# Kernel optimization log

Hardware: AMD Instinct MI355X
Metric: run time of the kernel (lower is better)

The kernel has to match this reference:

```python
"""One inference step of a hybrid diffusion / flow-matching backbone (2 trunk layers).

Layer 0 (even): adaLN-modulated input -> single combined input projection whose columns are
partitioned between a Hyena order-2 gated bidirectional long convolution (512 channels) and
multi-head latent attention (4 heads, low-rank KV, decoupled 2-D axial rotary key); outputs
concatenated -> one output projection -> DeepNorm post-LayerNorm; then squared-ReLU MLP.
Layer 1 (odd): grouped FNet mixing (real part of the 2-D DFT over (positions, 128-channel group))
-> linear map -> DeepNorm post-LayerNorm; then squared-ReLU MLP.

Inputs:
  x_prompt       (BATCH, SEQ, D_MODEL)            context tokens of new requests (group i)
  x_sample       (DEC_BATCH, DEC_SEQ, D_MODEL)    noisy latent tokens (group ii), grid width GRID_W
  cache_l0_ckv   (DEC_BATCH, PAST_LEN, KV_LORA)   cached RMS-normalised compressed context KV (layer 0)
  cache_l0_krope (DEC_BATCH, PAST_LEN, QK_ROPE)   cached context decoupled rotary key (no position)
  c              (DEC_BATCH, D_MODEL)             conditioning vectors of the latent requests
  c_ctx          (D_MODEL,)                       learned context modulation vector
  followed by the weights.
Outputs (tuple):
  y_prompt (BATCH, SEQ, D_MODEL), y_sample (DEC_BATCH, DEC_SEQ, D_MODEL),
  ctx_ckv (BATCH, SEQ, KV_LORA), ctx_krope (BATCH, SEQ, QK_ROPE)
"""
import math
import jax, jax.numpy as jnp
from jax import lax

D_MODEL = 1024
BATCH = 16
SEQ = 256
DEPTH = 2
DEC_BATCH = 2
DEC_SEQ = 4096
PAST_LEN = 256

GRID_W = 64
HY_CH = D_MODEL // 2
FILT_BANDS = 16
FILT_EMB = 1 + 2 * FILT_BANDS
FILT_ORDER = 64
FAST_DECAY_PCT = 0.3
SLOW_DECAY_PCT = 1.5
DECAY_TARGET = 1e-2
MAX_DECAY = math.log(DECAY_TARGET) / FAST_DECAY_PCT
MIN_DECAY = math.log(DECAY_TARGET) / SLOW_DECAY_PCT
SHORT_CONV = 3
MLA_HEADS = 4
QK_NOPE = 128
QK_ROPE = 64
V_HEAD = 128
Q_LORA = D_MODEL // 4
KV_LORA = D_MODEL // 8
ROPE_THETA = 10000.0
Q_BLOCK = 128
FN_GROUPS = 8
FN_GROUP_CH = D_MODEL // FN_GROUPS
D_FF = 4 * D_MODEL
ALPHA = (2 * DEPTH) ** 0.25
BETA = (8 * DEPTH) ** -0.25
LN_EPS = 1e-5
RMS_EPS = 1e-6
W_IN0 = 3 * HY_CH + Q_LORA + KV_LORA + QK_ROPE
MIX_OUT0 = HY_CH + MLA_HEADS * V_HEAD


def layer_norm_plain(x):
    xf = x.astype(jnp.float32)
    mu = jnp.mean(xf, axis=-1, keepdims=True)
    var = jnp.mean(jnp.square(xf - mu), axis=-1, keepdims=True)
    return (xf - mu) * lax.rsqrt(var + LN_EPS)


def layer_norm(x, g, b):
    y = layer_norm_plain(x) * g.astype(jnp.float32) + b.astype(jnp.float32)
    return y.astype(x.dtype)


def rms_norm(x, g):
    xf = x.astype(jnp.float32)
    y = xf * lax.rsqrt(jnp.mean(jnp.square(xf), axis=-1, keepdims=True) + RMS_EPS)
    return (y * g.astype(jnp.float32)).astype(x.dtype)


def modulation(cond, w, b):
    m = jax.nn.silu(cond) @ w + b
    return jnp.split(m[:, None, :], 6, axis=-1)


def adaln(x, shift, scale):
    return (layer_norm_plain(x) * (1.0 + scale.astype(jnp.float32)) + shift.astype(jnp.float32)).astype(x.dtype)


def post_residual(x, out, gate, g, b):
    return layer_norm(ALPHA * x + gate * out, g, b)


def short_conv3(x, w, b):
    xp = jnp.pad(x, ((0, 0), (1, 1), (0, 0)))
    return xp[:, :-2] * w[0] + xp[:, 1:-1] * w[1] + xp[:, 2:] * w[2] + b


def hyena_filters(L, w1, b1, freq, w2, b2, w3):
    f32 = jnp.float32
    t = jnp.linspace(0.0, 1.0, L, dtype=f32)[:, None]
    w_ang = 2.0 * math.pi * jnp.arange(L, dtype=f32) / L
    bands = jnp.linspace(1e-4, FILT_BANDS - 1, FILT_BANDS, dtype=f32)
    ang = w_ang[:, None] * bands[None, :]
    z = jnp.concatenate([t, jnp.cos(ang), -jnp.sin(ang)], axis=-1)
    fr = freq.astype(f32)
    h = jnp.sin(fr * (z @ w1.astype(f32) + b1.astype(f32)))
    h = jnp.sin(fr * (h @ w2.astype(f32) + b2.astype(f32)))
    h = h @ w3.astype(f32)
    deltas = jnp.abs(jnp.linspace(MIN_DECAY, MAX_DECAY, HY_CH, dtype=f32))
    decay = jnp.exp(-t * deltas[None, :])
    h = h.reshape(L, 2, HY_CH) * decay[:, None, :]
    h = h / jnp.sum(jnp.abs(h), axis=(0, 1), keepdims=True)
    return h[:, 0], h[:, 1]


def long_conv_bidir(u, h_fwd, h_bwd, skip):
    L = u.shape[1]
    uf = u.astype(jnp.float32)
    k = jnp.concatenate([h_fwd, jnp.zeros((1, HY_CH), jnp.float32), h_bwd[1:][::-1]], axis=0)
    U = jnp.fft.rfft(uf, n=2 * L, axis=1)
    K = jnp.fft.rfft(k, n=2 * L, axis=0)
    y = jnp.fft.irfft(U * K[None], n=2 * L, axis=1)[:, :L]
    return y + uf * skip.astype(jnp.float32)


def hyena_mixer(p, conv_w, conv_b, hf_w1, hf_b1, hf_freq, hf_w2, hf_b2, hf_w3, hf_skip):
    L = p.shape[1]
    p = short_conv3(p, conv_w, conv_b)
    x0, x1, v = jnp.split(p, 3, axis=-1)
    h_fwd, h_bwd = hyena_filters(L, hf_w1, hf_b1, hf_freq, hf_w2, hf_b2, hf_w3)
    v = long_conv_bidir(v * x1, h_fwd, h_bwd, hf_skip).astype(p.dtype)
    return v * x0


def grid_rope_tables(L):
    rows = L // GRID_W
    f32 = jnp.float32
    row = jnp.repeat(jnp.arange(rows, dtype=f32), GRID_W)
    col = jnp.tile(jnp.arange(GRID_W, dtype=f32), rows)
    half = QK_ROPE // 2
    inv = 1.0 / (ROPE_THETA ** (jnp.arange(0, half, 2, dtype=f32) / half))
    ar = row[:, None] * inv[None, :]
    ac = col[:, None] * inv[None, :]
    ang = jnp.stack([ar, ar, ac, ac], axis=1).reshape(L, QK_ROPE)
    return jnp.cos(ang), jnp.sin(ang)


def apply_rope(x, cos, sin):
    xs = x.reshape(x.shape[:-1] + (2, 2, QK_ROPE // 4))
    x1, x2 = xs[..., 0, :], xs[..., 1, :]
    rot = jnp.stack([-x2, x1], axis=-2).reshape(x.shape)
    return (x * cos + rot * sin).astype(x.dtype)


def block_attention(q, k, v):
    b, lq, h, dk = q.shape
    nb = lq // Q_BLOCK
    scale = 1.0 / math.sqrt(dk)
    qb = q.reshape(b, nb, Q_BLOCK, h, dk).transpose(1, 0, 2, 3, 4)

    def attend(q_blk):
        s = jnp.einsum('bqhd,bkhd->bhqk', q_blk, k).astype(jnp.float32) * scale
        p = jax.nn.softmax(s, axis=-1)
        return jnp.einsum('bhqk,bkhd->bqhd', p.astype(v.dtype), v)

    ob = lax.map(attend, qb)
    return ob.transpose(1, 0, 2, 3, 4).reshape(b, lq, h, v.shape[-1])


def mla_query(q_c, q_norm, q_up):
    b, l, _ = q_c.shape
    q = (rms_norm(q_c, q_norm) @ q_up).reshape(b, l, MLA_HEADS, QK_NOPE + QK_ROPE)
    return q[..., :QK_NOPE], q[..., QK_NOPE:]


def mla_attend(q_nope, q_pe, kv_n, k_pe, kv_up):
    b, lk, _ = kv_n.shape
    kv = (kv_n @ kv_up).reshape(b, lk, MLA_HEADS, QK_NOPE + V_HEAD)
    k_nope, v = kv[..., :QK_NOPE], kv[..., QK_NOPE:]
    k_rope = jnp.broadcast_to(k_pe[:, :, None, :], (b, lk, MLA_HEADS, QK_ROPE)).astype(k_nope.dtype)
    k = jnp.concatenate([k_nope, k_rope], axis=-1)
    q = jnp.concatenate([q_nope, q_pe.astype(q_nope.dtype)], axis=-1)
    o = block_attention(q, k, v)
    return o.reshape(o.shape[0], o.shape[1], MLA_HEADS * V_HEAD)


def ab_front(x, mods, w_in, hyena_p):
    h = adaln(x, mods[0], mods[1])
    z = h @ w_in
    hy, q_c, kv_c, k_pe = jnp.split(z, [3 * HY_CH, 3 * HY_CH + Q_LORA, 3 * HY_CH + Q_LORA + KV_LORA], axis=-1)
    y_hy = hyena_mixer(hy, *hyena_p)
    return y_hy, q_c, kv_c, k_pe


def layer_ab_context(x, mods, w_in, hyena_p, mla_p, w_out, g, b):
    q_norm, q_up, kv_norm, kv_up = mla_p
    y_hy, q_c, kv_c, k_pe = ab_front(x, mods, w_in, hyena_p)
    q_nope, q_pe = mla_query(q_c, q_norm, q_up)
    kv_n = rms_norm(kv_c, kv_norm)
    y_mla = mla_attend(q_nope, q_pe, kv_n, k_pe, kv_up)
    out = jnp.concatenate([y_hy, y_mla.astype(y_hy.dtype)], axis=-1) @ w_out
    return post_residual(x, out, mods[2], g, b), kv_n, k_pe


def layer_ab_latent(x, mods, ctx_ckv, ctx_krope, w_in, hyena_p, mla_p, w_out, g, b):
    q_norm, q_up, kv_norm, kv_up = mla_p
    L = x.shape[1]
    y_hy, q_c, kv_c, k_pe = ab_front(x, mods, w_in, hyena_p)
    cos, sin = grid_rope_tables(L)
    q_nope, q_pe = mla_query(q_c, q_norm, q_up)
    q_pe = apply_rope(q_pe, cos[None, :, None, :], sin[None, :, None, :])
    k_pe = apply_rope(k_pe, cos[None], sin[None])
    kv_n = rms_norm(kv_c, kv_norm)
    kv_all = jnp.concatenate([kv_n, ctx_ckv.astype(kv_n.dtype)], axis=1)
    kpe_all = jnp.concatenate([k_pe, ctx_krope.astype(k_pe.dtype)], axis=1)
    y_mla = mla_attend(q_nope, q_pe, kv_all, kpe_all, kv_up)
    out = jnp.concatenate([y_hy, y_mla.astype(y_hy.dtype)], axis=-1) @ w_out
    return post_residual(x, out, mods[2], g, b)


def fourier_mix(h):
    b, l, d = h.shape
    hg = h.astype(jnp.float32).reshape(b, l, FN_GROUPS, FN_GROUP_CH)
    y = jnp.fft.fft2(hg, axes=(1, 3), norm='ortho').real
    return y.reshape(b, l, d).astype(h.dtype)


def layer_c(x, mods, w_out, g, b):
    h = adaln(x, mods[0], mods[1])
    out = fourier_mix(h) @ w_out
    return post_residual(x, out, mods[2], g, b)


def channel_mixer(x, mods, w1, w2, g, b):
    h = adaln(x, mods[3], mods[4])
    out = jnp.square(jax.nn.relu(h @ w1)) @ w2
    return post_residual(x, out, mods[5], g, b)


def setup_inputs(seed: int = 0) -> dict:
    key = jax.random.key(seed)
    ks = iter(jax.random.split(key, 48))
    f32 = jnp.float32

    def nrm(shape, scale):
        return jax.random.normal(next(ks), shape, f32) * scale

    def gain(n):
        return 1.0 + nrm((n,), 0.02)

    d = D_MODEL
    inp = {}
    inp['x_prompt'] = nrm((BATCH, SEQ, d), 1.0)
    inp['x_sample'] = nrm((DEC_BATCH, DEC_SEQ, d), 1.0)
    inp['cache_l0_ckv'] = nrm((DEC_BATCH, PAST_LEN, KV_LORA), 1.0)
    inp['cache_l0_krope'] = nrm((DEC_BATCH, PAST_LEN, QK_ROPE), 1.0)
    inp['c'] = nrm((DEC_BATCH, d), 1.0)
    inp['c_ctx'] = nrm((d,), 1.0)
    inp['l0_ada_w'] = nrm((d, 6 * d), d ** -0.5)
    inp['l0_ada_b'] = nrm((6 * d,), 0.02)
    inp['l0_w_in'] = nrm((d, W_IN0), d ** -0.5)
    inp['l0_conv_w'] = nrm((SHORT_CONV, 3 * HY_CH), SHORT_CONV ** -0.5)
    inp['l0_conv_b'] = nrm((3 * HY_CH,), 0.02)
    inp['l0_hf_w1'] = nrm((FILT_EMB, FILT_ORDER), FILT_EMB ** -0.5)
    inp['l0_hf_b1'] = nrm((FILT_ORDER,), 0.1)
    inp['l0_hf_freq'] = 1.0 + nrm((FILT_ORDER,), 0.1)
    inp['l0_hf_w2'] = nrm((FILT_ORDER, FILT_ORDER), FILT_ORDER ** -0.5)
    inp['l0_hf_b2'] = nrm((FILT_ORDER,), 0.1)
    inp['l0_hf_w3'] = nrm((FILT_ORDER, 2 * HY_CH), FILT_ORDER ** -0.5)
    inp['l0_hf_skip'] = nrm((HY_CH,), 0.5)
    inp['l0_q_norm'] = gain(Q_LORA)
    inp['l0_q_up'] = nrm((Q_LORA, MLA_HEADS * (QK_NOPE + QK_ROPE)), Q_LORA ** -0.5)
    inp['l0_kv_norm'] = gain(KV_LORA)
    inp['l0_kv_up'] = nrm((KV_LORA, MLA_HEADS * (QK_NOPE + V_HEAD)), KV_LORA ** -0.5)
    inp['l0_w_out'] = nrm((MIX_OUT0, d), BETA * MIX_OUT0 ** -0.5)
    inp['l0_ln1_g'] = gain(d)
    inp['l0_ln1_b'] = nrm((d,), 0.02)
    inp['l0_mlp_w1'] = nrm((d, D_FF), d ** -0.5)
    inp['l0_mlp_w2'] = nrm((D_FF, d), BETA * D_FF ** -0.5)
    inp['l0_ln2_g'] = gain(d)
    inp['l0_ln2_b'] = nrm((d,), 0.02)
    inp['l1_ada_w'] = nrm((d, 6 * d), d ** -0.5)
    inp['l1_ada_b'] = nrm((6 * d,), 0.02)
    inp['l1_w_out'] = nrm((d, d), BETA * d ** -0.5)
    inp['l1_ln1_g'] = gain(d)
    inp['l1_ln1_b'] = nrm((d,), 0.02)
    inp['l1_mlp_w1'] = nrm((d, D_FF), d ** -0.5)
    inp['l1_mlp_w2'] = nrm((D_FF, d), BETA * D_FF ** -0.5)
    inp['l1_ln2_g'] = gain(d)
    inp['l1_ln2_b'] = nrm((d,), 0.02)
    return inp


def reference(x_prompt, x_sample, cache_l0_ckv, cache_l0_krope, c, c_ctx,
              l0_ada_w, l0_ada_b, l0_w_in, l0_conv_w, l0_conv_b,
              l0_hf_w1, l0_hf_b1, l0_hf_freq, l0_hf_w2, l0_hf_b2, l0_hf_w3, l0_hf_skip,
              l0_q_norm, l0_q_up, l0_kv_norm, l0_kv_up, l0_w_out,
              l0_ln1_g, l0_ln1_b, l0_mlp_w1, l0_mlp_w2, l0_ln2_g, l0_ln2_b,
              l1_ada_w, l1_ada_b, l1_w_out, l1_ln1_g, l1_ln1_b,
              l1_mlp_w1, l1_mlp_w2, l1_ln2_g, l1_ln2_b):
    hyena_p = (l0_conv_w, l0_conv_b, l0_hf_w1, l0_hf_b1, l0_hf_freq, l0_hf_w2, l0_hf_b2, l0_hf_w3, l0_hf_skip)
    mla_p = (l0_q_norm, l0_q_up, l0_kv_norm, l0_kv_up)
    ada_w = (l0_ada_w, l1_ada_w)
    ada_b = (l0_ada_b, l1_ada_b)
    ln1 = ((l0_ln1_g, l0_ln1_b), (l1_ln1_g, l1_ln1_b))
    mlp = ((l0_mlp_w1, l0_mlp_w2), (l1_mlp_w1, l1_mlp_w2))
    ln2 = ((l0_ln2_g, l0_ln2_b), (l1_ln2_g, l1_ln2_b))

    xc, xs = x_prompt, x_sample
    ctx_ckv = None
    ctx_krope = None
    for l in range(DEPTH):
        mc = modulation(c_ctx[None, :], ada_w[l], ada_b[l])
        ms = modulation(c, ada_w[l], ada_b[l])
        g1, b1 = ln1[l]
        if l % 2 == 0:
            xc, ctx_ckv, ctx_krope = layer_ab_context(xc, mc, l0_w_in, hyena_p, mla_p, l0_w_out, g1, b1)
            xs = layer_ab_latent(xs, ms, cache_l0_ckv, cache_l0_krope, l0_w_in, hyena_p, mla_p, l0_w_out, g1, b1)
        else:
            xc = layer_c(xc, mc, l1_w_out, g1, b1)
            xs = layer_c(xs, ms, l1_w_out, g1, b1)
        w1, w2 = mlp[l]
        g2, b2 = ln2[l]
        xc = channel_mixer(xc, mc, w1, w2, g2, b2)
        xs = channel_mixer(xs, ms, w1, w2, g2, b2)
    return (xc, xs, ctx_ckv, ctx_krope)
```

## Files before the change

### kernel.hip

```cpp
#include <hip/hip_runtime.h>
#include <hip/hip_bf16.h>
#include <cstdio>
#include <cstdint>
#include <cmath>
namespace pg8 {
#define PG8_LAS __attribute__((address_space(3)))
typedef unsigned short bf16_t;
typedef short bf16x8 __attribute__((ext_vector_type(8)));
typedef float f32x4 __attribute__((ext_vector_type(4)));
typedef unsigned u32x4 __attribute__((ext_vector_type(4)));
constexpr int BM = 256, BK = 64, HALF = 128, HTB = HALF * BK * 2  , STAGE_BYTES = 8 * HTB, NXCD = 8, WGM = 8;

__host__ __device__ __forceinline__ int lds_byte(int r, int c) { const int st = (r >> 4) * 2 + (c >> 5), rr = r & 15, cc = c & 31, ob = rr * 64 + cc * 2; return st * 1024 + (ob ^ (((ob >> 9) & 1) << 5)); }
__host__ __device__ __forceinline__ void stage_rc(int b, int& R, int& C) { const int st = b / 1024, sb = b % 1024, swz = sb ^ (((sb >> 9) & 1) << 5); R = (st >> 1) * 16 + swz / 64; C = (st & 1) * 32 + (swz % 64) / 2; }
__host__ __device__ __forceinline__ int perm32(int rho) { const int n = rho >> 4, i = rho & 15; return 8 * (i >> 2) + 4 * n + (i & 3); }

struct Unit { int pm, pn; int k0, nt, mode, slab, need, tile; };
struct Gemm { const bf16_t* A; const bf16_t* Bt; int M, N, K; };

struct StaticOrder {
    int nM, nN, nwg, G, c;
    __host__ __device__ void init(int M, int N, int G_, int c_) { nM = M / BM; nN = N / BM; nwg = nM * nN; G = G_; c = c_; }
    __host__ __device__ bool next(int i, Unit& u) const {
        const long L = (long)i * G + c; if (L >= nwg) return false;
        int wgid = (int)L; { const int q = nwg / NXCD, r = nwg % NXCD, xcd = wgid % NXCD, off = wgid / NXCD; wgid = (xcd < r ? xcd * (q + 1) : r * (q + 1) + (xcd - r) * q) + off; }
        const int nig = WGM * nN, gid = wgid / nig, fm = gid * WGM, gsz = (nM - fm) < WGM ? (nM - fm) : WGM;
        u.pm = fm + ((wgid % nig) % gsz); u.pn = (wgid % nig) / gsz; u.k0 = 0; u.nt = 0; u.mode = 0; u.slab = 0; u.need = 0; u.tile = 0; return true;
    }
    static constexpr bool SPLIT = false;
    __device__ __forceinline__ void a_ready(const Unit&) const {}
    __device__ __forceinline__ void done(const Unit&) const {}
};

struct SplitOrder {
    static constexpr bool SPLIT = true;
    int nM, nN, NT, per, c, lo, hi, tf, ns, give_last, P; float* slabs; unsigned* cnt;
    __device__ __forceinline__ void init(int M, int N, int K, int G_, int c_, float* slabs_, unsigned* cnt_) {
        nM = M / BM; nN = N / BM; NT = K / BK; c = c_; slabs = slabs_; cnt = cnt_;
        const int TU = nM * nN * NT; per = (TU + G_ - 1) / G_; per += per & 1;
        lo = c * per; hi = lo + per < TU ? lo + per : TU; if (lo >= TU) { lo = 0; hi = 0; }
        tf = lo / NT; ns = hi > lo ? (hi - 1) / NT - tf + 1 : 0; give_last = (hi % NT) != 0 ? 1 : 0;
        int a = per, b = NT; while (b) { const int t = a % b; a = b; b = t; } P = NT / a;
    }
    __device__ __forceinline__ int giver_index(int j) const { return j - j / P; }
    __device__ __forceinline__ bool next(int i, Unit& u) const {
        if (i >= ns) return false;
        int sidx; if (ns == 1) sidx = 0; else if (give_last && i == 0) sidx = ns - 1; else if (i == ns - 1) sidx = 0; else sidx = i - give_last + 1;
        const int T = tf + sidx, tlo = T * NT, thi = tlo + NT; const int a = lo > tlo ? lo : tlo, b = hi < thi ? hi : thi;
        const int nig = WGM * nN, gid = T / nig, fm = gid * WGM, gsz = (nM - fm) < WGM ? (nM - fm) : WGM;
        u.pm = fm + ((T % nig) % gsz); u.pn = (T % nig) / gsz; u.k0 = a - tlo; u.nt = b - a; u.tile = T;
        if (b != thi) { u.mode = 1; u.slab = giver_index(c); u.need = 0; }
        else if (a != tlo) { const int c0 = tlo / per; u.mode = 2; u.slab = giver_index(c0); u.need = c - c0; }
        else { u.mode = 0; u.slab = 0; u.need = 0; }
        return true;
    }
    __device__ __forceinline__ void a_ready(const Unit&) const {}
    __device__ __forceinline__ void done(const Unit&) const {}
};
__device__ __forceinline__ unsigned cvt_pk_bf16(float lo, float hi) { unsigned r; asm volatile("v_cvt_pk_bf16_f32 %0, %1, %2" : "=v"(r) : "v"(lo), "v"(hi)); return r; }
template <class Epi, class Sched, bool ALIGN_EPI = false, bool SP2 = false, int MF = 4>
__device__ __forceinline__ void gemm_phase(PG8_LAS unsigned char* lds, const Gemm g, const Sched& S, const Epi& E, const int tid) {
    const int wid = __builtin_amdgcn_readfirstlane(tid >> 6), lane = tid & 63, wr = wid >> 2, wc = wid & 3, fr = lane & 15, fq = lane >> 4;
    const int K = g.K, nt = K / BK;
    unsigned voffA[2], voffB[2];
#pragma unroll
    for (int i = 0; i < 2; ++i) { int R, C; stage_rc(tid * 16 + i * 8192, R, C); const int Rb = Epi::PERM ? ((R & ~31) + perm32(R & 31)) : R;
        voffA[i] = (unsigned)(R * K + C) * 2u; voffB[i] = (unsigned)(Rb * K + C) * 2u; }
    const size_t kstep = (size_t)(BK * 2);
    const size_t hstepB = (size_t)HALF * K * 2, tstepB = 2 * hstepB;
    const size_t hstepA = (size_t)(32 * MF) * K * 2, tstepA = 2 * hstepA;
    const unsigned ldsw = (unsigned)wid * 1024u;
    const int aoff = lds_byte(wr * (16 * MF) + fr, fq * 8), boff = lds_byte(wc * 32 + fr, fq * 8);
#define PG8_SA(b, h) (((b) * 2 + (h)) * HTB)
#define PG8_SB(b, h) ((4 + (b) * 2 + (h)) * HTB)
#define PG8_STAGE(bufoff, gbase, voff) do { _Pragma("unroll") for (int _i = 0; _i < 2; ++_i) \
        __builtin_amdgcn_global_load_lds((const unsigned*)((const char*)(gbase) + (voff)[_i]), (PG8_LAS unsigned*)(lds + (bufoff) + ldsw + _i * 8192), 16, 0, 0); } while (0)
#define PG8_LDA(dst, b, h) do { _Pragma("unroll") for (int m = 0; m < MF; ++m) _Pragma("unroll") for (int k = 0; k < 2; ++k) dst[m][k] = *(const PG8_LAS bf16x8*)(lds + PG8_SA(b, h) + aoff + m * 2048 + k * 1024); } while (0)
#define PG8_LDB(dst, b, h) do { _Pragma("unroll") for (int n = 0; n < 2; ++n) _Pragma("unroll") for (int k = 0; k < 2; ++k) dst[n][k] = *(const PG8_LAS bf16x8*)(lds + PG8_SB(b, h) + boff + n * 2048 + k * 1024); } while (0)
#define PG8_MMA(ai, bj, At, Bt) do { __builtin_amdgcn_s_setprio(1); _Pragma("unroll") for (int m = 0; m < MF; ++m) _Pragma("unroll") for (int n = 0; n < 2; ++n) _Pragma("unroll") for (int k = 0; k < 2; ++k) \
        acc[ai][bj][m][n] = __builtin_amdgcn_mfma_f32_16x16x32_bf16(Bt[n][k], At[m][k], acc[ai][bj][m][n], 0, 0, 0); __builtin_amdgcn_s_setprio(0); } while (0)
#define PG8_WAIT_V(n) asm volatile("s_waitcnt vmcnt(" #n ")" ::: "memory")
#define PG8_WAIT_L(n) asm volatile("s_waitcnt lgkmcnt(" #n ")" ::: "memory")
#define PG8_BAR __builtin_amdgcn_s_barrier()
#define PG8_SCHED __builtin_amdgcn_sched_barrier(0)
    Unit cur, nxt; int ui = 0;
    if (!S.next(0, cur)) return;
    f32x4 acc[2][2][4][2];
#pragma unroll
    for (int a = 0; a < 2; ++a)
#pragma unroll
        for (int b = 0; b < 2; ++b)
#pragma unroll
            for (int m = 0; m < 4; ++m)
#pragma unroll
                for (int n = 0; n < 2; ++n) acc[a][b][m][n] = (f32x4){0.f, 0.f, 0.f, 0.f};
    bf16x8 At[4][2], B0[2][2], B1[2][2];
    const char* cA = (const char*)g.A + (size_t)cur.pm * tstepA + (size_t)cur.k0 * kstep; const char* cB = (const char*)g.Bt + (size_t)cur.pn * tstepB + (size_t)cur.k0 * kstep;
    S.a_ready(cur);
    if constexpr (SP2) {
        PG8_STAGE(PG8_SB(0, 0), cB, voffB); PG8_STAGE(PG8_SB(0, 1), cB + hstepB, voffB); PG8_STAGE(PG8_SA(0, 0), cA, voffA); PG8_STAGE(PG8_SA(0, 1), cA + hstepA, voffA);
        if (wr == 1) PG8_BAR;
        PG8_WAIT_V(2); PG8_BAR;
        PG8_STAGE(PG8_SB(1, 0), cB + kstep, voffB); PG8_STAGE(PG8_SA(1, 0), cA + kstep, voffA); PG8_STAGE(PG8_SB(1, 1), cB + hstepB + kstep, voffB);
        PG8_WAIT_V(6); PG8_BAR;
    } else {
        PG8_STAGE(PG8_SB(0, 0), cB, voffB); PG8_STAGE(PG8_SA(0, 0), cA, voffA); PG8_STAGE(PG8_SB(0, 1), cB + hstepB, voffB); PG8_STAGE(PG8_SA(0, 1), cA + hstepA, voffA);
        if (wr == 1) PG8_BAR;
        PG8_WAIT_V(4); PG8_BAR;
        PG8_STAGE(PG8_SB(1, 0), cB + kstep, voffB); PG8_STAGE(PG8_SA(1, 0), cA + kstep, voffA); PG8_STAGE(PG8_SB(1, 1), cB + hstepB + kstep, voffB);
        PG8_WAIT_V(6); PG8_BAR;
    }
    for (;;) {
        const bool has_next = S.next(ui + 1, nxt);
        const char* nA = has_next ? (const char*)g.A + (size_t)nxt.pm * tstepA + (size_t)nxt.k0 * kstep : cA; const char* nB = has_next ? (const char*)g.Bt + (size_t)nxt.pn * tstepB + (size_t)nxt.k0 * kstep : cB;
        const int ntc = cur.nt ? cur.nt : nt;
        for (int t = 0; t < ntc; t += 2) {
            const bool last = (t == ntc - 2);
            const char* a1 = cA + (size_t)(t + 1) * kstep;
            const char* a2 = last ? nA : cA + (size_t)(t + 2) * kstep; const char* b2 = last ? nB : cB + (size_t)(t + 2) * kstep;
            const char* a3 = a2 + kstep; const char* b3 = b2 + kstep;
            if (last && has_next) S.a_ready(nxt);
            if constexpr (SP2) {
            PG8_LDB(B0, 0, 0); PG8_LDB(B1, 0, 1); PG8_SCHED; PG8_LDA(At, 0, 0); PG8_STAGE(PG8_SA(1, 1), a1 + hstepA, voffA);
            PG8_WAIT_V(8); PG8_WAIT_L(0); PG8_BAR; PG8_MMA(0, 0, At, B0); PG8_MMA(0, 1, At, B1); PG8_BAR; PG8_SCHED;
            PG8_LDA(At, 0, 1); PG8_STAGE(PG8_SB(0, 0), b2, voffB); PG8_STAGE(PG8_SB(0, 1), b2 + hstepB, voffB); PG8_STAGE(PG8_SA(0, 0), a2, voffA);
            PG8_WAIT_V(8); PG8_WAIT_L(0); PG8_BAR; PG8_MMA(1, 0, At, B0); PG8_MMA(1, 1, At, B1); PG8_BAR; PG8_SCHED;
            PG8_LDB(B0, 1, 0); PG8_LDB(B1, 1, 1); PG8_SCHED; PG8_LDA(At, 1, 0); PG8_STAGE(PG8_SA(0, 1), a2 + hstepA, voffA);
            PG8_WAIT_V(8); PG8_WAIT_L(0); PG8_BAR; PG8_MMA(0, 0, At, B0); PG8_MMA(0, 1, At, B1); PG8_BAR; PG8_SCHED;
            PG8_LDA(At, 1, 1); PG8_STAGE(PG8_SB(1, 0), b3, voffB); PG8_STAGE(PG8_SB(1, 1), b3 + hstepB, voffB); PG8_STAGE(PG8_SA(1, 0), a3, voffA);
            PG8_WAIT_V(8); PG8_WAIT_L(0); PG8_BAR; PG8_MMA(1, 0, At, B0); PG8_MMA(1, 1, At, B1); PG8_BAR; PG8_SCHED;
            } else {
            PG8_LDB(B0, 0, 0); PG8_SCHED; PG8_LDA(At, 0, 0); PG8_STAGE(PG8_SA(1, 1), a1 + hstepA, voffA);
            PG8_WAIT_L(8); PG8_BAR; PG8_WAIT_L(0); PG8_MMA(0, 0, At, B0); PG8_BAR; PG8_SCHED;
            PG8_LDB(B1, 0, 1); PG8_STAGE(PG8_SB(0, 0), b2, voffB);
            PG8_BAR; PG8_WAIT_L(0); PG8_MMA(0, 1, At, B1); PG8_BAR;
            PG8_LDA(At, 0, 1); PG8_STAGE(PG8_SA(0, 0), a2, voffA);
            PG8_BAR; PG8_WAIT_L(0); PG8_MMA(1, 0, At, B0); PG8_BAR; PG8_SCHED;
            PG8_STAGE(PG8_SB(0, 1), b2 + hstepB, voffB);
            PG8_WAIT_V(6); PG8_BAR; PG8_MMA(1, 1, At, B1); PG8_BAR;
            PG8_LDB(B0, 1, 0); PG8_SCHED; PG8_LDA(At, 1, 0); PG8_STAGE(PG8_SA(0, 1), a2 + hstepA, voffA);
            PG8_WAIT_L(8); PG8_BAR; PG8_WAIT_L(0); PG8_MMA(0, 0, At, B0); PG8_BAR; PG8_SCHED;
            PG8_LDB(B1, 1, 1); PG8_STAGE(PG8_SB(1, 0), b3, voffB);
            PG8_BAR; PG8_WAIT_L(0); PG8_MMA(0, 1, At, B1); PG8_BAR;
            PG8_LDA(At, 1, 1); PG8_STAGE(PG8_SA(1, 0), a3, voffA);
            PG8_BAR; PG8_WAIT_L(0); PG8_MMA(1, 0, At, B0); PG8_BAR; PG8_SCHED;
            PG8_STAGE(PG8_SB(1, 1), b3 + hstepB, voffB);
            PG8_WAIT_V(6); PG8_BAR; PG8_MMA(1, 1, At, B1); PG8_BAR;
            }
        }
        if constexpr (ALIGN_EPI) { if (wr == 0) PG8_BAR; }
        if constexpr (!Epi::AFTER_DRAIN) {
            Unit eu = cur; eu.pm = __builtin_amdgcn_readfirstlane(cur.pm); eu.pn = __builtin_amdgcn_readfirstlane(cur.pn); eu.slab = __builtin_amdgcn_readfirstlane(cur.slab); eu.tile = __builtin_amdgcn_readfirstlane(cur.tile);
            eu.need = __builtin_amdgcn_readfirstlane(cur.need); eu.mode = __builtin_amdgcn_readfirstlane(cur.mode);
            asm volatile("" : "+s"(eu.pm), "+s"(eu.pn), "+s"(eu.slab), "+s"(eu.tile), "+s"(eu.need), "+s"(eu.mode));
            if constexpr (Sched::SPLIT) {
                if (eu.mode == 1) {
                    const float* sp = S.slabs + (size_t)eu.slab * 65536 + wid * 8192 + lane * 4;
#pragma unroll
                    for (int a = 0; a < 2; ++a)
#pragma unroll
                        for (int b = 0; b < 2; ++b)
#pragma unroll
                            for (int m = 0; m < 4; ++m)
#pragma unroll
                                for (int n = 0; n < 2; ++n) { const f32x4 v = acc[a][b][m][n]; const float* p = sp + (((a * 2 + b) * 4 + m) * 2 + n) * 256;
                                    asm volatile("global_store_dwordx4 %0, %1, off sc1\n\ts_nop 1" :: "v"(p), "v"(v) : "memory"); }
                    asm volatile("s_waitcnt vmcnt(0)" ::: "memory");
                    if (lane == 0) __hip_atomic_fetch_add(S.cnt + eu.tile * 32, 1u, __ATOMIC_RELAXED, __HIP_MEMORY_SCOPE_AGENT);
                } else if (eu.mode == 2) {
                    unsigned sp_ = 0;
                    while ((unsigned)__builtin_amdgcn_readfirstlane(__hip_atomic_load(S.cnt + eu.tile * 32, __ATOMIC_RELAXED, __HIP_MEMORY_SCOPE_AGENT)) < 8u) { __builtin_amdgcn_s_sleep(8); if (++sp_ > (1u << 20)) break; }
                    __builtin_amdgcn_fence(__ATOMIC_ACQUIRE, "agent");
                    E.template run<true>(acc, eu, wr, wc, fr, fq, S.slabs + (size_t)eu.slab * 65536 + wid * 8192 + lane * 4);
                } else E.template run<false>(acc, eu, wr, wc, fr, fq, nullptr);
            } else E.template run<false>(acc, eu, wr, wc, fr, fq, nullptr);
            S.done(cur); }
        if (!has_next) break;
#pragma unroll
        for (int a = 0; a < 2; ++a)
#pragma unroll
            for (int b = 0; b < 2; ++b)
#pragma unroll
                for (int m = 0; m < 4; ++m)
#pragma unroll
                    for (int n = 0; n < 2; ++n) acc[a][b][m][n] = (f32x4){0.f, 0.f, 0.f, 0.f};
        cur = nxt; cA = nA; cB = nB; ++ui;
        if constexpr (ALIGN_EPI) { if (wr == 1) PG8_BAR; }
    }
    PG8_WAIT_V(0);
    if constexpr (!ALIGN_EPI) { if (wr == 0) PG8_BAR; }
    PG8_BAR;
    if constexpr (Epi::AFTER_DRAIN) { E.fused(acc, cur, wr, wc, fr, fq, lds, wid, lane); S.done(cur); }
#undef PG8_SA
#undef PG8_SB
#undef PG8_STAGE
#undef PG8_LDA
#undef PG8_LDB
#undef PG8_MMA
#undef PG8_WAIT_V
#undef PG8_WAIT_L
#undef PG8_BAR
#undef PG8_SCHED
}
}
#ifndef PG8_SP2
#define PG8_SP2 true
#endif
#ifndef PG8_ALIGN
#define PG8_ALIGN true
#endif
#ifndef MK_PER_PHASE
#define MK_PER_PHASE 0
#endif

constexpr int DM = 1024, FF = 4096;
constexpr int LP = 256, BP = 16, LS = 4096, BS = 2, PAST = 256;
constexpr int NP = BP * LP;
constexpr int NSR = BS * LS;
constexpr int MT = NP + NSR;
constexpr int MKV = MT + BS * PAST;
constexpr int LKS = LS + PAST;
constexpr int HY = 512, NH = 4, DQK = 192, DNOPE = 128, DROPE = 64, DVH = 128, QL = 256, KVL = 128;
constexpr int WINP = 2048;
constexpr float LN_EPS = 1e-5f, RMS_EPS = 1e-6f, ALPHA = 1.41421356237309515f;
constexpr int NPHASE = 17;

constexpr int att_shm_bytes = 2 * 16384 + 2 * 24576 + 2048 + 8 * 8 * 1024;
constexpr size_t MiB = 1u << 20, KiB = 1024;
constexpr size_t WS_CTL = 0, CTL_ZERO_BYTES = 1 * MiB;
constexpr size_t WS_MODS = 1 * MiB;
constexpr size_t WS_D256 = 1 * MiB + 256 * KiB;
constexpr size_t WS_H2 = 1 * MiB + 512 * KiB;
constexpr size_t WS_FPART_S = 3 * MiB;
constexpr size_t WS_FPART_P = 3 * MiB + 256 * KiB;
constexpr size_t WS_STATS = 3 * MiB + 512 * KiB;
constexpr size_t WS_WIN_T = 4 * MiB, WS_QUP_T = 8 * MiB, WS_KVUP_T = 8 * MiB + 512 * KiB, WS_WOUT0_T = 9 * MiB;
constexpr size_t WS_W1_0 = 11 * MiB, WS_W2_0 = 19 * MiB, WS_W1_1 = 27 * MiB, WS_W2_1 = 35 * MiB, WS_WFOLD_T = 43 * MiB;
constexpr size_t WS_T = 48 * MiB;
constexpr size_t WS_FT_S = 48 * MiB, WS_FT_P = 64 * MiB, WS_UT_S = 65 * MiB, WS_UT_P = 73 * MiB;
constexpr size_t WS_W1T = 80 * MiB, WS_CBD = 82 * MiB;
constexpr size_t WS_D4096 = 96 * MiB;
constexpr size_t WS_KF_S = 96 * MiB, WS_KF_P = 109 * MiB, WS_V_S = 115 * MiB, WS_V_P = 124 * MiB;
constexpr size_t WS_H = 128 * MiB;
constexpr size_t WS_P = 152 * MiB, WS_ZS = 188 * MiB, WS_QN = 212 * MiB, WS_KVN = 218 * MiB, WS_Q = 225 * MiB, WS_X0 = 243 * MiB;
constexpr size_t WS_HID = 152 * MiB, WS_UV = 152 * MiB;
constexpr size_t WS_END = 256 * MiB;
constexpr int CW_TMO = 0, CW_Q = 64, CW_BAR = 4096, CW_ATT = 16384, CW_SPLIT = 32768;
constexpr size_t WS_APART = 152 * MiB; constexpr int APART_F = 8 * 4 * 16 * 64 + 8 * 128;

constexpr int RING_BYTES = 131072, LDSCTL_OFF = 160 * 1024 - 512, MISC_OFF = LDSCTL_OFF + 320, LDS_BYTES = 160 * 1024;
static_assert(att_shm_bytes <= LDSCTL_OFF, "attention scratch fits below the LDS control words");

#define GAS __attribute__((address_space(1)))
#define LAS __attribute__((address_space(3)))
typedef unsigned short bf16;
typedef unsigned v4u __attribute__((ext_vector_type(4)));
typedef unsigned v2u __attribute__((ext_vector_type(2)));
typedef float f32x4 __attribute__((ext_vector_type(4)));
typedef GAS unsigned gu32;
#define RLX_AGENT __ATOMIC_RELAXED, __HIP_MEMORY_SCOPE_AGENT
#define LDS_WAIT() asm volatile("s_waitcnt lgkmcnt(0)" ::: "memory")
__device__ __forceinline__ unsigned f2bf(float f) { unsigned u = __builtin_bit_cast(unsigned, f); return (u + 0x7fffu + ((u >> 16) & 1u)) >> 16; }
__device__ __forceinline__ unsigned pk2(float lo, float hi) { return f2bf(lo) | (f2bf(hi) << 16); }
__device__ __forceinline__ float bf2f(unsigned short b) { return __builtin_bit_cast(float, (unsigned)b << 16); }
__device__ __forceinline__ float wave_sum(float v) {
#pragma unroll
    for (int o = 1; o < 64; o <<= 1) v += __shfl_xor(v, o);
    return v;
}
__device__ __forceinline__ float fsin_rev(float rev) { return __builtin_amdgcn_sinf(__builtin_amdgcn_fractf(rev)); }
__device__ __forceinline__ float fcos_rev(float rev) { return __builtin_amdgcn_cosf(__builtin_amdgcn_fractf(rev)); }
constexpr float INV_2PI = 0.15915494309189535f;
__device__ __forceinline__ float fexp(float x) { return __builtin_amdgcn_exp2f(x * 1.4426950408889634f); }

__device__ __forceinline__ int fresh_lane() { int l; asm volatile("v_mbcnt_lo_u32_b32 %0, -1, 0\n\tv_mbcnt_hi_u32_b32 %0, -1, %0" : "=v"(l)); return l; }
#define XB_TMO      128
#define XB_XCNT(j)  (256  + 64 * (j))
#define XB_XSUB(j)  (1280 + 64 * (j))
#define XB_XGEN(j)  (2304 + 64 * (j))
#define XB_TOP      3328
#define XB_TOPGEN   3392
#define XCD_BAR_WORDS 3456
#define XB_SPIN_CAP (1u << 23)
__device__ __forceinline__ unsigned xb_ld(unsigned* p)              { return __hip_atomic_load(p, __ATOMIC_RELAXED, __HIP_MEMORY_SCOPE_AGENT); }
__device__ __forceinline__ unsigned xb_add(unsigned* p, unsigned v) { return __hip_atomic_fetch_add(p, v, __ATOMIC_RELAXED, __HIP_MEMORY_SCOPE_AGENT); }
__device__ __forceinline__ unsigned xb_xcc_id() { return (unsigned)__builtin_amdgcn_s_getreg((3 << 11) | 20) & 0xFu; }
#define XB_SPIN(cond, bar) do { unsigned _sp = 0; while (cond) { __builtin_amdgcn_s_sleep(1); \
    if ((++_sp & 255u) == 0u) { if (xb_ld(&(bar)[XB_TMO])) break; if (_sp > XB_SPIN_CAP) { atomicAdd(&(bar)[XB_TMO], 1u); break; } } } } while (0)
struct XcdBarrier { unsigned* bar; unsigned x; volatile LAS unsigned* st; };
__device__ __forceinline__ XcdBarrier xcd_barrier_post(unsigned* bar, volatile LAS unsigned* st) {
    XcdBarrier b; b.bar = bar; b.x = xb_xcc_id(); b.st = st;
    if (threadIdx.x == 0) (void)xb_add(&bar[XB_XCNT(b.x)], 1u);
    return b;
}
__device__ __forceinline__ void xcd_barrier_complete(unsigned* bar, unsigned x, unsigned& nloc, unsigned& nx) {
    const unsigned G = gridDim.x * gridDim.y * gridDim.z;
    unsigned sum, cnt, mine, sp = 0u;
    for (;;) {
        sum = 0u; cnt = 0u; mine = 0u;
#pragma unroll
        for (unsigned j = 0; j < 16; ++j) { const unsigned c = xb_ld(&bar[XB_XCNT(j)]); sum += c; cnt += (c > 0u) ? 1u : 0u; mine = (j == x) ? c : mine; }
        if (sum == G) break;
        __builtin_amdgcn_s_sleep(1);
        if ((++sp & 255u) == 0u) { if (xb_ld(&bar[XB_TMO])) break; if (sp > XB_SPIN_CAP) { atomicAdd(&bar[XB_TMO], 1u); break; } }
    }
    nloc = mine > 0u ? mine : 1u; nx = cnt > 0u ? cnt : 1u;
}
__device__ __forceinline__ void xcd_barrier(const XcdBarrier& b) {
    asm volatile("s_waitcnt vmcnt(0)" ::: "memory");
    __syncthreads();
    if (threadIdx.x == 0) {
        unsigned* bar = b.bar;
        __builtin_amdgcn_s_waitcnt(0);
        unsigned nloc = b.st[0], nx = b.st[1];
        if (nloc == 0u) { xcd_barrier_complete(bar, b.x, nloc, nx); b.st[0] = nloc; b.st[1] = nx; }
        const unsigned old = xb_add(&bar[XB_XSUB(b.x)], 1u);
        const unsigned gen = old / nloc;
        if (old + 1u == (gen + 1u) * nloc) {
            __builtin_amdgcn_fence(__ATOMIC_RELEASE, "agent");
            asm volatile("s_waitcnt vmcnt(0)" ::: "memory");
            const unsigned og = xb_add(&bar[XB_TOP], 1u);
            const unsigned tg = og / nx;
            if (og + 1u == (tg + 1u) * nx) xb_add(&bar[XB_TOPGEN], 1u);
            else XB_SPIN(xb_ld(&bar[XB_TOPGEN]) == tg, bar);
            __builtin_amdgcn_fence(__ATOMIC_ACQUIRE, "agent");
            xb_add(&bar[XB_XGEN(b.x)], 1u);
            asm volatile("s_waitcnt vmcnt(0)" ::: "memory");
        } else {
            XB_SPIN(xb_ld(&bar[XB_XGEN(b.x)]) == gen, bar);
            __builtin_amdgcn_fence(__ATOMIC_ACQUIRE, "agent");
            asm volatile("s_waitcnt vmcnt(0)" ::: "memory");
        }
    }
    __syncthreads();
}

struct Args { const float* in[38]; float* out; unsigned char* ws; int ph_lo, ph_hi, li, mask; };
enum { I_XP = 0, I_XS, I_CKV, I_CKR, I_C, I_CCTX, I_ADA0_W, I_ADA0_B, I_WIN, I_CONVW, I_CONVB, I_HFW1, I_HFB1, I_HFFREQ, I_HFW2, I_HFB2, I_HFW3, I_HFSKIP,
       I_QNORM, I_QUP, I_KVNORM, I_KVUP, I_WOUT0, I_LN1G0, I_LN1B0, I_W1_0, I_W2_0, I_LN2G0, I_LN2B0, I_ADA1_W, I_ADA1_B, I_WOUT1, I_LN1G1, I_LN1B1, I_W1_1, I_W2_1, I_LN2G1, I_LN2B1 };
constexpr size_t OUT_CKV = (size_t)MT * DM, OUT_CKR = OUT_CKV + (size_t)NP * KVL;

__device__ __forceinline__ int req_of_row(int m) { return m < NP ? 0 : 1 + (m - NP) / LS; }

using pg8::f32x4; using pg8::Unit; using pg8::BM; using pg8::HALF; using pg8::cvt_pk_bf16;
typedef unsigned u32x4 __attribute__((ext_vector_type(4)));
__device__ __forceinline__ u32x4 pack8(const f32x4& a, const f32x4& b) { u32x4 w; w.x = cvt_pk_bf16(a[0], a[1]); w.y = cvt_pk_bf16(a[2], a[3]); w.z = cvt_pk_bf16(b[0], b[1]); w.w = cvt_pk_bf16(b[2], b[3]); return w; }

#define SLAB_ADD(v, ai, bj, m, n) do { if constexpr (SL) (v) += *(const f32x4*)(slab + ((((ai) * 2 + (bj)) * 4 + (m)) * 2 + (n)) * 256); } while (0)
template <int MF = 4> struct EpiWin {
    static constexpr bool PERM = true, AFTER_DRAIN = false;
    bf16* P; float* ZS;
    template <bool SL> __device__ __forceinline__ void run(const f32x4 (&acc)[2][2][4][2], const Unit& u, int wr, int wc, int fr, int fq, const float* slab) const {
        const int row0 = u.pm * (64 * MF) + wr * (16 * MF) + fr, colt = u.pn * BM + wc * 32 + 8 * fq;
#pragma unroll
        for (int ai = 0; ai < 2; ++ai)
#pragma unroll
            for (int m = 0; m < MF; ++m) { const int row = row0 + ai * (32 * MF) + m * 16;
#pragma unroll
                for (int bj = 0; bj < 2; ++bj) { const int col = colt + bj * HALF; f32x4 a0 = acc[ai][bj][m][0], a1 = acc[ai][bj][m][1]; SLAB_ADD(a0, ai, bj, m, 0); SLAB_ADD(a1, ai, bj, m, 1);
                    if (u.pn < 6) *(u32x4*)(P + (size_t)row * 1536 + col) = pack8(a0, a1);
                    else { float* d = ZS + (size_t)row * 512 + (col - 1536); *(f32x4*)d = a0; *(f32x4*)(d + 4) = a1; } } }
    }
};
struct EpiStore {
    static constexpr bool PERM = true, AFTER_DRAIN = false;
    bf16* O; int ld;
    template <bool SL> __device__ __forceinline__ void run(const f32x4 (&acc)[2][2][4][2], const Unit& u, int wr, int wc, int fr, int fq, const float* slab) const {
        const int row0 = u.pm * BM + wr * 64 + fr, colt = u.pn * BM + wc * 32 + 8 * fq;
#pragma unroll
        for (int ai = 0; ai < 2; ++ai)
#pragma unroll
            for (int m = 0; m < 4; ++m) { const int row = row0 + ai * HALF + m * 16;
#pragma unroll
                for (int bj = 0; bj < 2; ++bj) *(u32x4*)(O + (size_t)row * ld + colt + bj * HALF) = pack8(acc[ai][bj][m][0], acc[ai][bj][m][1]); }
    }
};
struct EpiKV {
    static constexpr bool PERM = true, AFTER_DRAIN = false;
    bf16 *KFs, *KFp, *Vs, *Vp;
    template <bool SL> __device__ __forceinline__ void run(const f32x4 (&acc)[2][2][4][2], const Unit& u, int wr, int wc, int fr, int fq, const float* slab) const {
        const int m0 = u.pm * BM; bf16* kf; bf16* vv; int lk, key0, b;
        if (m0 < NP) { b = m0 / LP; key0 = 0; lk = LP; kf = KFp; vv = Vp; }
        else if (m0 < MT) { b = (m0 - NP) / LS; key0 = (m0 - NP) % LS; lk = LKS; kf = KFs; vv = Vs; }
        else { b = (m0 - MT) / PAST; key0 = LS + (m0 - MT) % PAST; lk = LKS; kf = KFs; vv = Vs; }
        const int h = u.pn;
        int rloc = wr * 64 + fr, c8 = wc * 32 + 8 * fq; asm volatile("" : "+v"(rloc), "+v"(c8));
#pragma unroll
        for (int ai = 0; ai < 2; ++ai)
#pragma unroll
            for (int m = 0; m < 4; ++m) { const int key = key0 + rloc + ai * HALF + m * 16; const size_t kr = (size_t)(b * NH + h) * lk + key;
                *(u32x4*)(kf + kr * DQK + c8) = pack8(acc[ai][0][m][0], acc[ai][0][m][1]);
                *(u32x4*)(vv + kr * DVH + c8) = pack8(acc[ai][1][m][0], acc[ai][1][m][1]); }
    }
};
template <int MF = 4, bool FROM_T = false> struct EpiRes {
    static constexpr bool PERM = false, AFTER_DRAIN = false;
    const float* xp; const float* xs; const float* gate;
    bf16* T; const float* stats; const float* lng; const float* lnb;
    template <bool SL> __device__ __forceinline__ void run(const f32x4 (&acc)[2][2][4][2], const Unit& u, int wr, int wc, int fr, int fq, const float* slab) const {
        const int m0 = u.pm * (64 * MF), row0 = m0 + wr * (16 * MF) + fr, col0 = u.pn * BM + wc * 32 + 4 * fq;
#pragma unroll
        for (int bj = 0; bj < 2; ++bj)
#pragma unroll
            for (int n = 0; n < 2; ++n) { const int col = col0 + bj * HALF + n * 16;
                f32x4 g4, b4; if constexpr (FROM_T) { g4 = *(const f32x4*)(lng + col); b4 = *(const f32x4*)(lnb + col); }
#pragma unroll
                for (int ai = 0; ai < 2; ++ai)
#pragma unroll
                    for (int m = 0; m < MF; ++m) { const int row = row0 + ai * (32 * MF) + m * 16;
                        const f32x4 gg = *(const f32x4*)(gate + (size_t)req_of_row(row) * 6144 + col);
                        f32x4 xv;
                        if constexpr (FROM_T) { const v2u w = *(const v2u*)(T + (size_t)row * DM + col); const float mean = stats[2 * row], rstd = stats[2 * row + 1];
                            const f32x4 t = {bf2f((unsigned short)(w.x & 0xffffu)), bf2f((unsigned short)(w.x >> 16)), bf2f((unsigned short)(w.y & 0xffffu)), bf2f((unsigned short)(w.y >> 16))};
                            xv = (t - mean) * rstd * g4 + b4; }
                        else { const float* xr = (row < NP) ? xp + (size_t)row * DM : xs + (size_t)(row - NP) * DM; xv = *(const f32x4*)(xr + col); }
                        f32x4 a = acc[ai][bj][m][n]; SLAB_ADD(a, ai, bj, m, n);
                        const f32x4 t2 = xv * ALPHA + gg * a; v2u o; o.x = cvt_pk_bf16(t2[0], t2[1]); o.y = cvt_pk_bf16(t2[2], t2[3]); *(v2u*)(T + (size_t)row * DM + col) = o; } }
    }
};
struct EpiUp {
    static constexpr bool PERM = true, AFTER_DRAIN = false;
    bf16* H;
    template <bool SL> __device__ __forceinline__ void run(const f32x4 (&acc)[2][2][4][2], const Unit& u, int wr, int wc, int fr, int fq, const float* slab) const {
        const int row0 = u.pm * BM + wr * 64 + fr, colt = u.pn * BM + wc * 32 + 8 * fq;
#pragma unroll
        for (int ai = 0; ai < 2; ++ai)
#pragma unroll
            for (int m = 0; m < 4; ++m) { const int row = row0 + ai * HALF + m * 16;
#pragma unroll
                for (int bj = 0; bj < 2; ++bj) { f32x4 a = acc[ai][bj][m][0], b = acc[ai][bj][m][1];
#pragma unroll
                    for (int e = 0; e < 4; ++e) { const float x = fmaxf(a[e], 0.f), y = fmaxf(b[e], 0.f); a[e] = x * x; b[e] = y * y; }
                    *(u32x4*)(H + (size_t)row * FF + colt + bj * HALF) = pack8(a, b); } }
    }
};
struct EpiDft {
    static constexpr bool PERM = true, AFTER_DRAIN = false;
    bf16* UV; int L, tokbase;
    template <bool SL> __device__ __forceinline__ void run(const f32x4 (&acc)[2][2][4][2], const Unit& u, int wr, int wc, int fr, int fq, const float* slab) const {
        int rl = wr * 64 + fr, cl = wc * 32 + 8 * fq; asm volatile("" : "+v"(rl), "+v"(cl));
        const int rho0 = u.pm * BM + rl, n0 = u.pn * BM + cl, hl = L >> 1;
#pragma unroll
        for (int ai = 0; ai < 2; ++ai)
#pragma unroll
            for (int m = 0; m < 4; ++m) { const int rho = rho0 + ai * HALF + m * 16; const int part = rho > hl ? 1 : 0; const int k = part ? rho - hl : rho;
#pragma unroll
                for (int bj = 0; bj < 2; ++bj) { const int n = n0 + bj * HALF, b = n >> 10, c = n & 1023;
                    f32x4 a0 = acc[ai][bj][m][0], a1 = acc[ai][bj][m][1]; SLAB_ADD(a0, ai, bj, m, 0); SLAB_ADD(a1, ai, bj, m, 1);
                    bf16* r1 = UV + (size_t)(tokbase + b * L + k) * 2048 + part * 1024 + c;
                    *(u32x4*)r1 = pack8(a0, a1);
                    if (k != 0 && k != hl) { bf16* r2 = UV + (size_t)(tokbase + b * L + (L - k)) * 2048 + part * 1024 + c;
                        *(u32x4*)r2 = part ? pack8(-a0, -a1) : pack8(a0, a1); }
                    else if (part == 0) { unsigned zz = 0u; asm volatile("" : "+v"(zz)); *(u32x4*)(r1 + 1024) = (u32x4){zz, zz, zz, zz}; } } }
    }
};

namespace att {
using bf16x8 = __attribute__((ext_vector_type(8))) short;
using s16x4  = __attribute__((ext_vector_type(4))) short;
using f32x16 = __attribute__((ext_vector_type(16))) float;
constexpr int DK = 192, DV = 128, NW = 8, QBLK = 32, KVBLK = 64;
constexpr float SCALE = 0.07216878364870322f;
constexpr float THR = 8.f;
constexpr int SHM_V = KVBLK * DV * 2, SHM_K = KVBLK * DK * 2, SHM_QR = 2 * SHM_V + 2 * SHM_K + NW * 64 * 4, NQR = 4  , SHM_ATTN = SHM_QR + NW * (12 - NQR) * 1024;
#define KSWZ(row, colB) ((row) * 384 + ((colB) ^ (((row) & 7) << 4)))
#define SBAR() __builtin_amdgcn_sched_barrier(0)
__device__ __forceinline__ int crow(int r, int hi) { return (r & 3) + 8 * (r >> 2) + 4 * hi; }
__device__ __forceinline__ unsigned cvtpk(float lo, float hi) { unsigned r; asm volatile("v_cvt_pk_bf16_f32 %0, %1, %2" : "=v"(r) : "v"(lo), "v"(hi)); return r; }
__device__ __forceinline__ void partialSM(f32x16& p0, f32x16& p1, float& m_reg, float& mn, float& alpha) {
  constexpr float C = SCALE * 1.4426950408889634f;
  float pmax = p0[0];
#pragma unroll
  for (int r = 1; r < 16; ++r) pmax = fmaxf(pmax, p0[r]);
#pragma unroll
  for (int r = 0; r < 16; ++r) pmax = fmaxf(pmax, p1[r]);
  { auto rr = __builtin_amdgcn_permlane32_swap(__float_as_uint(pmax), __float_as_uint(pmax), false, false);
    pmax = fmaxf(__uint_as_float(rr[0]), __uint_as_float(rr[1])); }
  if (__builtin_expect(__all(pmax - m_reg <= THR / SCALE), 1)) { mn = m_reg; alpha = 1.f; }
  else { mn = fmaxf(m_reg, pmax); alpha = __builtin_amdgcn_exp2f((m_reg - mn) * C); m_reg = mn; }
  float mnC = -mn * C;
#pragma unroll
  for (int r = 0; r < 16; ++r) p0[r] = fmaf(p0[r], C, mnC);
#pragma unroll
  for (int r = 0; r < 16; ++r) p1[r] = fmaf(p1[r], C, mnC);
#pragma unroll
  for (int r = 0; r < 16; ++r) p0[r] = __builtin_amdgcn_exp2f(p0[r]);
}
__device__ __forceinline__ void finishSM(f32x16& p0, f32x16& p1, float alpha, float& l_reg, bf16x8& pa0, bf16x8& pa1, bf16x8& pa2, bf16x8& pa3) {
#pragma unroll
  for (int r = 0; r < 16; ++r) p1[r] = __builtin_amdgcn_exp2f(p1[r]);
  float ps = 0;
#pragma unroll
  for (int r = 0; r < 16; ++r) ps += p0[r];
#pragma unroll
  for (int r = 0; r < 16; ++r) ps += p1[r];
  { auto rr = __builtin_amdgcn_permlane32_swap(__float_as_uint(ps), __float_as_uint(ps), false, false);
    ps = __uint_as_float(rr[0]) + __uint_as_float(rr[1]); }
  l_reg = l_reg * alpha + ps;
#define PK4(P, BASE, OUT) do { unsigned a0 = cvtpk(P[BASE + 0], P[BASE + 1]), a1 = cvtpk(P[BASE + 2], P[BASE + 3]);   \
    unsigned b0 = cvtpk(P[BASE + 4], P[BASE + 5]), b1 = cvtpk(P[BASE + 6], P[BASE + 7]);                              \
    auto r0 = __builtin_amdgcn_permlane32_swap(a0, b0, false, false); auto r1 = __builtin_amdgcn_permlane32_swap(a1, b1, false, false); \
    u32x4 w = {r0[0], r1[0], r0[1], r1[1]}; OUT = __builtin_bit_cast(bf16x8, w); } while (0)
  PK4(p0, 0, pa0); PK4(p0, 8, pa1); PK4(p1, 0, pa2); PK4(p1, 8, pa3);
#undef PK4
}
__device__ __forceinline__ void qkt(f32x16& p0, f32x16& p1, const LAS char* Ks, const bf16x8* qr, const LAS char* qrl, int r32, int hi) {
  p0 = f32x16{}; p1 = f32x16{};
#pragma unroll
  for (int d0 = 0; d0 < 12; ++d0) { const int cb = (d0 * 16 + hi * 8) * 2;
    bf16x8 b0 = *reinterpret_cast<const LAS bf16x8*>(Ks + KSWZ(r32, cb));
    bf16x8 b1 = *reinterpret_cast<const LAS bf16x8*>(Ks + KSWZ(32 + r32, cb));
    const bf16x8 qf = d0 < NQR ? qr[d0 < NQR ? d0 : 0] : *reinterpret_cast<const LAS bf16x8*>(qrl + (d0 - NQR) * 1024);
    p0 = __builtin_amdgcn_mfma_f32_32x32x16_bf16(b0, qf, p0, 0, 0, 0);
    p1 = __builtin_amdgcn_mfma_f32_32x32x16_bf16(b1, qf, p1, 0, 0, 0); }
}
__device__ __forceinline__ int v_st(int k, int c) { const int kk = (k & ~0xC) | ((k & 4) << 1) | ((k & 8) >> 1); return ((kk >> 3) * 4 + (c >> 5)) * 512 + ((kk & 7) * 32 + (c & 31)) * 2; }
__device__ __forceinline__ int v_rd_base(int lane) { return ((lane & 3) << 3) | (((lane >> 2) & 3) << 6) | (((lane >> 4) & 1) << 5) | (((lane >> 5) & 1) << 8); }
constexpr int v_rd_off(int d0, int ks, int half) { return d0 * 512 + ks * 4096 + half * 2048; }
template <int OFF> __device__ __forceinline__ s16x4 tr_read(int vb) {
  s16x4 r; asm volatile("ds_read_b64_tr_b16 %0, %1 offset:%2" : "=&v"(r) : "v"(vb), "i"(OFF) : "memory"); return r;
}
template <int D0> __device__ __forceinline__ void pv_one(f32x16& od, int vb, bf16x8 pa0, bf16x8 pa1, bf16x8 pa2, bf16x8 pa3) {
  const s16x4 l0 = tr_read<v_rd_off(D0, 0, 0)>(vb), h0 = tr_read<v_rd_off(D0, 0, 1)>(vb), l1 = tr_read<v_rd_off(D0, 1, 0)>(vb), h1 = tr_read<v_rd_off(D0, 1, 1)>(vb);
  const s16x4 l2 = tr_read<v_rd_off(D0, 2, 0)>(vb), h2 = tr_read<v_rd_off(D0, 2, 1)>(vb), l3 = tr_read<v_rd_off(D0, 3, 0)>(vb), h3 = tr_read<v_rd_off(D0, 3, 1)>(vb);
  asm volatile("s_waitcnt lgkmcnt(0)" ::: "memory"); SBAR();
#define PK(L, H) (bf16x8){L[0], L[1], L[2], L[3], H[0], H[1], H[2], H[3]}
  od = __builtin_amdgcn_mfma_f32_32x32x16_bf16(pa0, PK(l0, h0), od, 0, 0, 0);
  od = __builtin_amdgcn_mfma_f32_32x32x16_bf16(pa1, PK(l1, h1), od, 0, 0, 0);
  od = __builtin_amdgcn_mfma_f32_32x32x16_bf16(pa2, PK(l2, h2), od, 0, 0, 0);
  od = __builtin_amdgcn_mfma_f32_32x32x16_bf16(pa3, PK(l3, h3), od, 0, 0, 0);
#undef PK
}
__device__ __forceinline__ void pv_d0(f32x16* o, int vb, bf16x8 pa0, bf16x8 pa1, bf16x8 pa2, bf16x8 pa3) {
  pv_one<0>(o[0], vb, pa0, pa1, pa2, pa3); pv_one<1>(o[1], vb, pa0, pa1, pa2, pa3); pv_one<2>(o[2], vb, pa0, pa1, pa2, pa3); pv_one<3>(o[3], vb, pa0, pa1, pa2, pa3);
}
constexpr int LDQ = 768, LDK = DK, LDV = DV, LDO = 1024;
__device__ __forceinline__ void attn_dense_body(const bf16* __restrict__ Qb, const bf16* __restrict__ Kh, const bf16* __restrict__ Vh, bf16* __restrict__ Ob, int seq, int pos0, LAS char* lds, const int tid, float* part, unsigned* cnt, volatile LAS unsigned* misc) {
  const int wid = tid >> 6, lane = tid & 63, r32 = lane & 31, hi = lane >> 5;
  LAS char* V_lds = lds; LAS char* K_lds = lds + 2 * SHM_V;
  LAS float* ws = (LAS float*)(lds + 2 * SHM_V + 2 * SHM_K) + wid * 64; LAS float* li_l = ws; LAS float* al_l = ws + 32;
  float m_reg = -1e30f, l_reg = 0; f32x16 o[4] = {}; bf16x8 qr[NQR];
  const LAS char* qrl = lds + SHM_QR + wid * (12 - NQR) * 1024 + lane * 16;
  const bf16* Qw = Qb + (long)(wid * QBLK + r32) * LDQ + hi * 8;
#pragma unroll
  for (int d0 = 0; d0 < NQR; ++d0) qr[d0] = *reinterpret_cast<const bf16x8*>(Qw + d0 * 16);
  LAS char* qw = lds + SHM_QR + wid * (12 - NQR) * 1024 + lane * 16;
#pragma unroll
  for (int d0 = NQR; d0 < 8; ++d0) *(LAS bf16x8*)(qw + (d0 - NQR) * 1024) = *reinterpret_cast<const bf16x8*>(Qw + d0 * 16);
  {
    bf16x8 f0 = *reinterpret_cast<const bf16x8*>(Qw + 128), f1 = *reinterpret_cast<const bf16x8*>(Qw + 144), f2 = *reinterpret_cast<const bf16x8*>(Qw + 160), f3 = *reinterpret_cast<const bf16x8*>(Qw + 176);
    if (pos0 >= 0) { const int pos = pos0 + wid * QBLK + r32; const float pr = (float)(pos >> 6), pc = (float)(pos & 63);
#pragma unroll
      for (int i = 0; i < 8; ++i) { const float inv = __builtin_amdgcn_exp2f(-(float)(8 * hi + i) * (13.287712379549449f / 16.0f));
        { const float rev = pr * inv * INV_2PI, cs = fcos_rev(rev), sn = fsin_rev(rev); const float a = bf2f((unsigned short)f0[i]), b = bf2f((unsigned short)f1[i]);
          f0[i] = (short)f2bf(a * cs - b * sn); f1[i] = (short)f2bf(b * cs + a * sn); }
        { const float rev = pc * inv * INV_2PI, cs = fcos_rev(rev), sn = fsin_rev(rev); const float a = bf2f((unsigned short)f2[i]), b = bf2f((unsigned short)f3[i]);
          f2[i] = (short)f2bf(a * cs - b * sn); f3[i] = (short)f2bf(b * cs + a * sn); } } }
    *(LAS bf16x8*)(qw + (8 - NQR) * 1024) = f0; *(LAS bf16x8*)(qw + (9 - NQR) * 1024) = f1; *(LAS bf16x8*)(qw + (10 - NQR) * 1024) = f2; *(LAS bf16x8*)(qw + (11 - NQR) * 1024) = f3;
  }
  const int sr = tid >> 4, sc = (tid & 15) * 8, vst0 = v_st(sr, sc), vst1 = v_st(32 + sr, sc);
  const int kr = tid >> 3, kc = tid & 7, kgo = kr * LDK + kc * 8, kst = KSWZ(kr, kc * 16);
  const int vb0 = (int)(unsigned)(uintptr_t)V_lds + v_rd_base(lane);
  bf16x8 vs0, vs1, ks0, ks1, ks2;
#define SLOAD(k0) do { vs0 = *reinterpret_cast<const bf16x8*>(&Vh[(long)((k0) + sr) * LDV + sc]); vs1 = *reinterpret_cast<const bf16x8*>(&Vh[(long)((k0) + 32 + sr) * LDV + sc]); \
    ks0 = *reinterpret_cast<const bf16x8*>(&Kh[(long)(k0) * LDK + kgo]); ks1 = *reinterpret_cast<const bf16x8*>(&Kh[(long)(k0) * LDK + kgo + 64]); \
    ks2 = *reinterpret_cast<const bf16x8*>(&Kh[(long)(k0) * LDK + kgo + 128]); } while (0)
#define SWRITE(b) do { *(LAS bf16x8*)(V_lds + (b) * SHM_V + vst0) = vs0; *(LAS bf16x8*)(V_lds + (b) * SHM_V + vst1) = vs1; \
    *(LAS bf16x8*)(K_lds + (b) * SHM_K + kst) = ks0; *(LAS bf16x8*)(K_lds + (b) * SHM_K + kst + 128) = ks1; *(LAS bf16x8*)(K_lds + (b) * SHM_K + kst + 256) = ks2; } while (0)
#define SWAIT() asm volatile("s_waitcnt vmcnt(0)" ::: "memory")
#define RESC(a) do { if (__any((a) < 1.f)) { if (hi == 0) al_l[r32] = (a); asm volatile("s_waitcnt lgkmcnt(0)" ::: "memory"); \
    _Pragma("unroll") for (int d = 0; d < 4; ++d) _Pragma("unroll") for (int r = 0; r < 16; ++r) o[d][r] *= al_l[crow(r, hi)]; } } while (0)
  f32x16 pA0, pA1, pB0, pB1; float mnA, mnB, alA, alB; bf16x8 pa0, pa1, pa2, pa3; const int NT = seq / KVBLK;
  SLOAD(0); SWAIT(); SWRITE(0); __syncthreads();
  qkt(pA0, pA1, K_lds, qr, qrl, r32, hi); partialSM(pA0, pA1, m_reg, mnA, alA);
  SLOAD(KVBLK);
  SWAIT(); SWRITE(1); __syncthreads();
  for (int j = 1; j + 1 < NT; j += 2) {
    SBAR(); qkt(pB0, pB1, K_lds + SHM_K, qr, qrl, r32, hi);
    finishSM(pA0, pA1, alA, l_reg, pa0, pa1, pa2, pa3); SBAR();
    SLOAD((j + 1) * KVBLK); SBAR();
    pv_d0(o, vb0, pa0, pa1, pa2, pa3); partialSM(pB0, pB1, m_reg, mnB, alB);
    __syncthreads(); SWAIT(); SWRITE(0);
    RESC(alB); __syncthreads();
    SBAR(); qkt(pA0, pA1, K_lds, qr, qrl, r32, hi);
    finishSM(pB0, pB1, alB, l_reg, pa0, pa1, pa2, pa3); SBAR();
    SLOAD((j + 2) * KVBLK); SBAR();
    pv_d0(o, vb0 + SHM_V, pa0, pa1, pa2, pa3); partialSM(pA0, pA1, m_reg, mnA, alA);
    __syncthreads(); SWAIT(); SWRITE(1);
    RESC(alA); __syncthreads();
  }
  SBAR(); qkt(pB0, pB1, K_lds + SHM_K, qr, qrl, r32, hi);
  finishSM(pA0, pA1, alA, l_reg, pa0, pa1, pa2, pa3); SBAR();
  pv_d0(o, vb0, pa0, pa1, pa2, pa3); partialSM(pB0, pB1, m_reg, mnB, alB);
  __syncthreads(); RESC(alB);
  finishSM(pB0, pB1, alB, l_reg, pa0, pa1, pa2, pa3); SBAR();
  pv_d0(o, vb0 + SHM_V, pa0, pa1, pa2, pa3);
  bf16* Ow = Ob + (long)(wid * QBLK) * LDO;
  bool write_out = true; float g1 = 1.f;
  if (part) {
    if (tid == 0) misc[1] = __hip_atomic_fetch_add(cnt, 1u, __ATOMIC_RELAXED, __HIP_MEMORY_SCOPE_AGENT);
    __syncthreads();
    const unsigned ticket = misc[1];
    float* po = part + (size_t)wid * (4 * 16 * 64) + lane * 4; float* pml = part + 8 * 4 * 16 * 64 + wid * 128 + lane;
    if (ticket == 0u) {
#pragma unroll
      for (int d0 = 0; d0 < 4; ++d0)
#pragma unroll
        for (int r4 = 0; r4 < 4; ++r4) { const f32x4 v = {o[d0][4 * r4], o[d0][4 * r4 + 1], o[d0][4 * r4 + 2], o[d0][4 * r4 + 3]}; const float* p = po + (d0 * 4 + r4) * 256;
          asm volatile("global_store_dwordx4 %0, %1, off sc1\n\ts_nop 1" :: "v"(p), "v"(v) : "memory"); }
      __hip_atomic_store((unsigned*)pml, __float_as_uint(m_reg), __ATOMIC_RELAXED, __HIP_MEMORY_SCOPE_AGENT); __hip_atomic_store((unsigned*)pml + 64, __float_as_uint(l_reg), __ATOMIC_RELAXED, __HIP_MEMORY_SCOPE_AGENT);
      asm volatile("s_waitcnt vmcnt(0)" ::: "memory"); __syncthreads();
      if (tid == 0) __hip_atomic_store(cnt + 1, 1u, __ATOMIC_RELAXED, __HIP_MEMORY_SCOPE_AGENT);
      write_out = false;
    } else {
      if (tid == 0) { unsigned sp = 0; while (__hip_atomic_load(cnt + 1, __ATOMIC_RELAXED, __HIP_MEMORY_SCOPE_AGENT) == 0u) { __builtin_amdgcn_s_sleep(2); if (++sp > (1u << 22)) break; }
        __builtin_amdgcn_fence(__ATOMIC_ACQUIRE, "agent"); asm volatile("s_waitcnt vmcnt(0)" ::: "memory"); }
      __syncthreads();
      constexpr float C = SCALE * 1.4426950408889634f;
      const float m2 = pml[0], l2 = pml[64]; const float mn = fmaxf(m_reg, m2);
      const float f1 = __builtin_amdgcn_exp2f((m_reg - mn) * C), f2 = __builtin_amdgcn_exp2f((m2 - mn) * C); const float il = __builtin_amdgcn_rcpf(l_reg * f1 + l2 * f2);
      if (hi == 0) { li_l[r32] = f1 * il; al_l[r32] = f2 * il; } asm volatile("s_waitcnt lgkmcnt(0)" ::: "memory");
#pragma unroll
      for (int r4 = 0; r4 < 4; ++r4)
#pragma unroll
        for (int d0 = 0; d0 < 4; ++d0) { const f32x4 pv = *(const f32x4*)(po + (d0 * 4 + r4) * 256);
#pragma unroll
          for (int e = 0; e < 4; ++e) { const int r = 4 * r4 + e; o[d0][r] = o[d0][r] * li_l[crow(r, hi)] + pv[e] * al_l[crow(r, hi)]; } }
      g1 = 0.f;
    }
  }
  if (write_out) {
    if (g1 != 0.f) {
      if (hi == 0) li_l[r32] = l_reg; asm volatile("s_waitcnt lgkmcnt(0)" ::: "memory");
#pragma unroll
      for (int r = 0; r < 16; ++r) { const float rl = __builtin_amdgcn_rcpf(li_l[crow(r, hi)]);
#pragma unroll
        for (int d0 = 0; d0 < 4; ++d0) o[d0][r] *= rl; }
    }
#pragma unroll
    for (int r = 0; r < 16; ++r) { const int orow = crow(r, hi);
#pragma unroll
      for (int d0 = 0; d0 < 4; ++d0) Ow[(long)orow * LDO + d0 * 32 + r32] = (bf16)f2bf(o[d0][r]); }
  }
  __syncthreads();
#undef SLOAD
#undef SWRITE
#undef SWAIT
#undef RESC
}
#undef KSWZ
#undef SBAR
}
__device__ __forceinline__ void transpose_item(const float* W, int K, int N, bf16* WT, int ldk, LAS float* scr, int item, int lane) {
    const int nblk = N / 32, kb = item / nblk, nb = item % nblk, k0 = 64 * kb, n0 = 32 * nb;
#pragma unroll
    for (int i = 0; i < 32; ++i) { const int kk = 2 * i + (lane >> 5); scr[kk * 33 + (lane & 31)] = W[(size_t)(k0 + kk) * N + n0 + (lane & 31)]; }
    LDS_WAIT(); asm volatile("" ::: "memory");
    const int c = lane & 7;
#pragma unroll
    for (int j = 0; j < 4; ++j) { const int n = (lane >> 3) + 8 * j; const LAS float* s = scr + (8 * c) * 33 + n;
        v4u o; o.x = pk2(s[0 * 33], s[1 * 33]); o.y = pk2(s[2 * 33], s[3 * 33]); o.z = pk2(s[4 * 33], s[5 * 33]); o.w = pk2(s[6 * 33], s[7 * 33]);
        *(v4u*)(WT + (size_t)(n0 + n) * ldk + k0 + 8 * c) = o; }
    LDS_WAIT(); asm volatile("" ::: "memory");
}
constexpr int WI_L0 = 992 + 96 + 64 + 512 + 2 * 2048 + 512, WI_ALL = WI_L0 + 2 * 2048;
__device__ __forceinline__ void weight_item(const Args& args, unsigned char* ws, LAS float* scr, int idx, int lane) {
    constexpr int I0 = 992, I1 = 96, I2 = 64, I3 = 512, I4 = 2048;
    int r = idx, K, N, ldk; size_t off; const float* W;
    if (r < I0) { W = args.in[I_WIN]; K = 1024; N = 1984; ldk = 1024; off = WS_WIN_T; }
    else if ((r -= I0) < I1) { W = args.in[I_QUP]; K = 256; N = 768; ldk = 256; off = WS_QUP_T; }
    else if ((r -= I1) < I2) { W = args.in[I_KVUP]; K = 128; N = 1024; ldk = 256; off = WS_KVUP_T; }
    else if ((r -= I2) < I3) { W = args.in[I_WOUT0]; K = 1024; N = 1024; ldk = 1024; off = WS_WOUT0_T; }
    else if ((r -= I3) < I4) { W = args.in[I_W1_0]; K = 1024; N = 4096; ldk = 1024; off = WS_W1_0; }
    else if ((r -= I4) < I4) { W = args.in[I_W2_0]; K = 4096; N = 1024; ldk = 4096; off = WS_W2_0; }
    else if ((r -= I4) < I3) { W = args.in[I_WOUT1]; K = 1024; N = 1024; ldk = 1024; off = WS_W1T; }
    else if ((r -= I3) < I4) { W = args.in[I_W1_1]; K = 1024; N = 4096; ldk = 1024; off = WS_W1_1; }
    else { r -= I4; W = args.in[I_W2_1]; K = 4096; N = 1024; ldk = 4096; off = WS_W2_1; }
    transpose_item(W, K, N, (bf16*)(ws + off), ldk, scr, r, lane);
}
__device__ __forceinline__ void row_stats(const f32x4 (&v)[4], float& mean, float& rstd) {
    float s = 0.f;
#pragma unroll
    for (int j = 0; j < 4; ++j) s += (v[j][0] + v[j][1]) + (v[j][2] + v[j][3]);
    mean = wave_sum(s) * (1.f / DM); float q = 0.f;
#pragma unroll
    for (int j = 0; j < 4; ++j) { const f32x4 d = v[j] - mean; q += (d[0] * d[0] + d[1] * d[1]) + (d[2] * d[2] + d[3] * d[3]); }
    rstd = __builtin_amdgcn_rsqf(wave_sum(q) * (1.f / DM) + LN_EPS);
}
__device__ __forceinline__ void load_row(const bf16* p, int lane, f32x4 (&v)[4]) {
#pragma unroll
    for (int j = 0; j < 4; ++j) { const v2u w = ((const v2u*)p)[lane + 64 * j]; v[j] = (f32x4){bf2f((unsigned short)(w.x & 0xffffu)), bf2f((unsigned short)(w.x >> 16)), bf2f((unsigned short)(w.y & 0xffffu)), bf2f((unsigned short)(w.y >> 16))}; }
}
__device__ __forceinline__ void load_row(const float* p, int lane, f32x4 (&v)[4]) {
#pragma unroll
    for (int j = 0; j < 4; ++j) v[j] = ((const f32x4*)p)[lane + 64 * j];
}
__device__ __forceinline__ void adaln_store(const f32x4 (&v)[4], const float* shift, const float* scale, bf16* hrow, int lane) {
    float mean, rstd; row_stats(v, mean, rstd);
#pragma unroll
    for (int j = 0; j < 4; ++j) { const int c = 4 * lane + 256 * j; const f32x4 sc = *(const f32x4*)(scale + c), sh = *(const f32x4*)(shift + c);
        const f32x4 h = (v[j] - mean) * rstd * (sc + 1.0f) + sh;
        v2u w; w.x = pk2(h[0], h[1]); w.y = pk2(h[2], h[3]); *(v2u*)(hrow + c) = w; }
}
__device__ __forceinline__ void ln_affine(f32x4 (&v)[4], const float* g, const float* b, int lane, float* st = nullptr) {
    float mean, rstd; row_stats(v, mean, rstd);
    if (st && lane == 0) { st[0] = mean; st[1] = rstd; }
#pragma unroll
    for (int j = 0; j < 4; ++j) { const int c = 4 * lane + 256 * j; v[j] = (v[j] - mean) * rstd * *(const f32x4*)(g + c) + *(const f32x4*)(b + c); }
}
__device__ __forceinline__ void store_row(float* p, int lane, const f32x4 (&v)[4]) {
#pragma unroll
    for (int j = 0; j < 4; ++j) ((f32x4*)p)[lane + 64 * j] = v[j];
}

namespace hconv {
using bf16x8 = __attribute__((ext_vector_type(8))) short;
using f32x16 = __attribute__((ext_vector_type(16))) float;
constexpr int UB = 8256;
constexpr int SLOT = 16384 + 2 * UB;
__device__ __forceinline__ int crow(int r, int hi) { return (r & 3) + 8 * (r >> 2) + 4 * hi; }
__device__ __forceinline__ void item(const bf16* __restrict__ GRB, const bf16* __restrict__ UT, const float* __restrict__ FP, const float* __restrict__ skipv, const bf16* __restrict__ X0, bf16* __restrict__ YM,
                                     int ch0, LAS unsigned char* lds, const int tid, const int lane, const int wave) {
    for (int q = tid; q < 4 * 1024; q += 512) { const int ch = q >> 10, i = q & 1023; const v4u v = ((const v4u*)(GRB + (size_t)(ch0 + ch) * 8192))[i]; *(LAS v4u*)(lds + ch * SLOT + 16 * i) = v; }
    for (int q = tid; q < 4 * 1024; q += 512) { const int ch = q >> 10, b = (q >> 9) & 1, i = q & 511; const v4u v = ((const v4u*)(UT + ((size_t)b * HY + ch0 + ch) * LS))[i];
        *(LAS v4u*)(lds + ch * SLOT + 16384 + b * UB + 32 + 16 * i) = v; }
    if (tid < 32) { const int ch = tid >> 3, b = (tid >> 2) & 1, j = tid & 3; const v4u z = {0u, 0u, 0u, 0u};
        *(LAS v4u*)(lds + ch * SLOT + 16384 + b * UB + (j < 2 ? 16 * j : 32 + 8192 + 16 * (j - 2))) = z; }
    __syncthreads();
    v2u x0v[16];
    {
        const int slot = wave & 3, khalf = wave >> 2;
        const LAS unsigned char* gr = lds + slot * SLOT; const LAS unsigned char* ubuf = gr + 16384;
        const int r = lane & 31, h = lane >> 5, c = r & 15, b = r >> 4, c0 = c & 1, c1 = c >> 1;
        const LAS unsigned char* ap = gr + 992 + 16 * h - 32 * r + khalf * (129 * 32);
        const LAS unsigned char* bp = ubuf + b * UB + 16 * h + 4 * c1 + khalf * (129 * 32);
        const unsigned sh = 16u * (unsigned)c0;
        const int ch = ch0 + slot;
        const float nsum = wave_sum(FP[ch * 64 + lane] + FP[(HY + ch) * 64 + lane]); const float inv_norm = 1.f / nsum; const float skn = skipv[ch] * nsum;
        const LAS bf16* ul = (const LAS bf16*)(ubuf + b * UB + 32);
        f32x16 acc[8];
#pragma unroll
        for (int Q = 0; Q < 8; ++Q)
#pragma unroll
            for (int g = 0; g < 16; ++g) acc[Q][g] = khalf ? 0.f : skn * bf2f(ul[16 * (32 * Q + crow(g, h)) + c]);
        int nks = khalf ? 128 : 129; asm volatile("" : "+s"(nks));
        unsigned aa = (unsigned)(uintptr_t)ap, ba = (unsigned)(uintptr_t)bp;
        bf16x8 fa0, fa1, fa2, fa3, fa4, fa5, fa6, fa7, fb0, fb1, fb2, fb3, fb4, fb5, fb6, fb7; v2u da01, da23, db01, db23; unsigned da4, db4;
#define HC_LD(F0, F1, F2, F3, F4, F5, F6, F7, D01, D23, D4) do { \
            asm volatile("ds_read_b128 %0, %1 offset:7168" : "=v"(F0) : "v"(aa)); asm volatile("ds_read_b128 %0, %1 offset:6144" : "=v"(F1) : "v"(aa)); \
            asm volatile("ds_read2_b32 %0, %1 offset1:1" : "=v"(D01) : "v"(ba)); asm volatile("ds_read2_b32 %0, %1 offset0:2 offset1:3" : "=v"(D23) : "v"(ba)); asm volatile("ds_read_b32 %0, %1 offset:16" : "=v"(D4) : "v"(ba)); \
            asm volatile("ds_read_b128 %0, %1 offset:5120" : "=v"(F2) : "v"(aa)); asm volatile("ds_read_b128 %0, %1 offset:4096" : "=v"(F3) : "v"(aa)); \
            asm volatile("ds_read_b128 %0, %1 offset:3072" : "=v"(F4) : "v"(aa)); asm volatile("ds_read_b128 %0, %1 offset:2048" : "=v"(F5) : "v"(aa)); \
            asm volatile("ds_read_b128 %0, %1 offset:1024" : "=v"(F6) : "v"(aa)); asm volatile("ds_read_b128 %0, %1" : "=v"(F7) : "v"(aa)); __builtin_amdgcn_sched_barrier(0); } while (0)
#define HC_WAIT(F0, F1, F2, F3, F4, F5, F6, F7, D01, D23, D4) do { __builtin_amdgcn_sched_barrier(0); asm volatile("s_waitcnt lgkmcnt(0)" : "+v"(F0), "+v"(F1), "+v"(F2), "+v"(F3), "+v"(F4), "+v"(F5), "+v"(F6), "+v"(F7), "+v"(D01), "+v"(D23), "+v"(D4)); \
            __builtin_amdgcn_sched_barrier(0); } while (0)
#define HC_MMA(F0, F1, F2, F3, F4, F5, F6, F7, D01, D23, D4) do { u32x4 bw; bw.x = __builtin_amdgcn_alignbit(D01.y, D01.x, sh); bw.y = __builtin_amdgcn_alignbit(D23.x, D01.y, sh); bw.z = __builtin_amdgcn_alignbit(D23.y, D23.x, sh); \
            bw.w = __builtin_amdgcn_alignbit(D4, D23.y, sh); const bf16x8 bf = __builtin_bit_cast(bf16x8, bw); \
            acc[0] = __builtin_amdgcn_mfma_f32_32x32x16_bf16(F0, bf, acc[0], 0, 0, 0); acc[1] = __builtin_amdgcn_mfma_f32_32x32x16_bf16(F1, bf, acc[1], 0, 0, 0); \
            acc[2] = __builtin_amdgcn_mfma_f32_32x32x16_bf16(F2, bf, acc[2], 0, 0, 0); acc[3] = __builtin_amdgcn_mfma_f32_32x32x16_bf16(F3, bf, acc[3], 0, 0, 0); \
            acc[4] = __builtin_amdgcn_mfma_f32_32x32x16_bf16(F4, bf, acc[4], 0, 0, 0); acc[5] = __builtin_amdgcn_mfma_f32_32x32x16_bf16(F5, bf, acc[5], 0, 0, 0); \
            acc[6] = __builtin_amdgcn_mfma_f32_32x32x16_bf16(F6, bf, acc[6], 0, 0, 0); acc[7] = __builtin_amdgcn_mfma_f32_32x32x16_bf16(F7, bf, acc[7], 0, 0, 0); } while (0)
        HC_LD(fa0, fa1, fa2, fa3, fa4, fa5, fa6, fa7, da01, da23, da4);
        int npair = nks >> 1;
        for (int kp = 0; kp < npair; ++kp) {
            HC_WAIT(fa0, fa1, fa2, fa3, fa4, fa5, fa6, fa7, da01, da23, da4);
            aa += 32; ba += 32; HC_LD(fb0, fb1, fb2, fb3, fb4, fb5, fb6, fb7, db01, db23, db4);
            HC_MMA(fa0, fa1, fa2, fa3, fa4, fa5, fa6, fa7, da01, da23, da4);
            HC_WAIT(fb0, fb1, fb2, fb3, fb4, fb5, fb6, fb7, db01, db23, db4);
            aa += 32; ba += 32; HC_LD(fa0, fa1, fa2, fa3, fa4, fa5, fa6, fa7, da01, da23, da4);
            HC_MMA(fb0, fb1, fb2, fb3, fb4, fb5, fb6, fb7, db01, db23, db4);
        }
        HC_WAIT(fa0, fa1, fa2, fa3, fa4, fa5, fa6, fa7, da01, da23, da4);
        if (nks & 1) HC_MMA(fa0, fa1, fa2, fa3, fa4, fa5, fa6, fa7, da01, da23, da4);
#undef HC_LD
#undef HC_WAIT
#undef HC_MMA
#pragma unroll
        for (int i = 0; i < 16; ++i) { const int q = tid + 512 * i; x0v[i] = *(const v2u*)(X0 + ((size_t)NP + q) * HY + ch0); }
        asm volatile("s_waitcnt lgkmcnt(0)" ::: "memory");
        __syncthreads();
        LAS f32x4* xch = (LAS f32x4*)(lds + slot * SLOT);
        if (khalf) {
#pragma unroll
            for (int Q = 0; Q < 8; ++Q)
#pragma unroll
                for (int g4 = 0; g4 < 4; ++g4) xch[(Q * 4 + g4) * 64 + lane] = (f32x4){acc[Q][4 * g4], acc[Q][4 * g4 + 1], acc[Q][4 * g4 + 2], acc[Q][4 * g4 + 3]};
        }
        __syncthreads();
        if (!khalf) {
#pragma unroll
            for (int Q = 0; Q < 8; ++Q)
#pragma unroll
                for (int g4 = 0; g4 < 4; ++g4) { const f32x4 o = xch[(Q * 4 + g4) * 64 + lane]; acc[Q][4 * g4] += o[0]; acc[Q][4 * g4 + 1] += o[1]; acc[Q][4 * g4 + 2] += o[2]; acc[Q][4 * g4 + 3] += o[3]; }
        }
        asm volatile("s_waitcnt lgkmcnt(0)" ::: "memory");
        __syncthreads();
        if (!khalf) {
            LAS bf16* yl = (LAS bf16*)(lds + slot * SLOT);
#pragma unroll
            for (int Q = 0; Q < 8; ++Q)
#pragma unroll
                for (int g = 0; g < 16; ++g) { const int t = 16 * (32 * Q + crow(g, h)) + c; yl[b * LS + t] = (bf16)f2bf(acc[Q][g] * inv_norm); }
        }
    }
    __syncthreads();
#pragma unroll
    for (int i = 0; i < 16; ++i) { const int q = tid + 512 * i; const size_t row = (size_t)NP + q; const v2u xv = x0v[i];
        const float y0 = bf2f(*(const LAS bf16*)(lds + 0 * SLOT + 2 * q)), y1 = bf2f(*(const LAS bf16*)(lds + 1 * SLOT + 2 * q)), y2 = bf2f(*(const LAS bf16*)(lds + 2 * SLOT + 2 * q)), y3 = bf2f(*(const LAS bf16*)(lds + 3 * SLOT + 2 * q));
        v2u o; o.x = pk2(y0 * bf2f((unsigned short)(xv.x & 0xffffu)), y1 * bf2f((unsigned short)(xv.x >> 16))); o.y = pk2(y2 * bf2f((unsigned short)(xv.y & 0xffffu)), y3 * bf2f((unsigned short)(xv.y >> 16)));
        *(v2u*)(YM + row * DM + ch0) = o; }
    __syncthreads();
}
constexpr int PUB = 576, PSLOT = 1024 + 16 * PUB;
__device__ __forceinline__ void prompt_item(const float* __restrict__ FT, const bf16* __restrict__ UT, const float* __restrict__ FP, const float* __restrict__ skipv, const bf16* __restrict__ X0, bf16* __restrict__ YM,
                                            int ch0, LAS unsigned char* lds, const int tid, const int lane, const int wave) {
    const int ch = ch0 + wave; LAS unsigned char* slot = lds + wave * PSLOT;
    {
        LAS bf16* gr = (LAS bf16*)slot;
#pragma unroll
        for (int i = 0; i < 8; ++i) { const int e = lane + 64 * i; const int d = LP - e; float v = 0.f; if (e != 0) v = d >= 0 ? FT[(size_t)ch * LP + d] : FT[(size_t)(HY + ch) * LP - d]; gr[e] = (bf16)f2bf(v); }
#pragma unroll
        for (int i = 0; i < 8; ++i) { const int q = lane + 64 * i, b = q >> 5, j = q & 31; const v4u v = ((const v4u*)(UT + ((size_t)b * HY + ch) * LP))[j]; *(LAS v4u*)(slot + 1024 + b * PUB + 32 + 16 * j) = v; }
        { const int b = lane >> 2, j = lane & 3; const v4u z = {0u, 0u, 0u, 0u}; *(LAS v4u*)(slot + 1024 + b * PUB + (j < 2 ? 16 * j : 32 + 512 + 16 * (j - 2))) = z; }
    }
    asm volatile("s_waitcnt vmcnt(0) lgkmcnt(0)" ::: "memory");
    const int r = lane & 31, h = lane >> 5, c = r & 15, bh = r >> 4, c0 = c & 1, c1 = c >> 1; const unsigned sh = 16u * (unsigned)c0;
    const float nsum = ((FP[ch * 4] + FP[ch * 4 + 1]) + (FP[ch * 4 + 2] + FP[ch * 4 + 3])) + ((FP[(HY + ch) * 4] + FP[(HY + ch) * 4 + 1]) + (FP[(HY + ch) * 4 + 2] + FP[(HY + ch) * 4 + 3]));
    const float inv_norm = 1.f / nsum, skn = skipv[ch] * nsum;
    const LAS unsigned char* ubuf = slot + 1024;
    f32x16 acc[8];
#pragma unroll
    for (int ct = 0; ct < 8; ++ct) { const LAS bf16* ul = (const LAS bf16*)(ubuf + (2 * ct + bh) * PUB + 32);
#pragma unroll
        for (int g = 0; g < 16; ++g) acc[ct][g] = g < 8 ? skn * bf2f(ul[16 * crow(g, h) + c]) : 0.f; }
    const LAS unsigned char* ap = slot + 2 * (240 - 16 * (r < 15 ? r : 15) + 8 * h);
    const LAS unsigned char* bp = ubuf + bh * PUB + 16 * h + 4 * c1;
    int nks = 17; asm volatile("" : "+s"(nks));
    for (int ks = 0; ks < nks; ++ks) {
        const bf16x8 af = *(const LAS bf16x8*)(ap + 32 * ks);
#pragma unroll
        for (int ct = 0; ct < 8; ++ct) { const LAS unsigned* bq = (const LAS unsigned*)(bp + 2 * ct * PUB + 32 * ks);
            const unsigned d0 = bq[0], d1 = bq[1], d2 = bq[2], d3 = bq[3], d4 = bq[4];
            u32x4 bw; bw.x = __builtin_amdgcn_alignbit(d1, d0, sh); bw.y = __builtin_amdgcn_alignbit(d2, d1, sh); bw.z = __builtin_amdgcn_alignbit(d3, d2, sh); bw.w = __builtin_amdgcn_alignbit(d4, d3, sh);
            acc[ct] = __builtin_amdgcn_mfma_f32_32x32x16_bf16(af, __builtin_bit_cast(bf16x8, bw), acc[ct], 0, 0, 0); }
    }
    asm volatile("s_waitcnt lgkmcnt(0)" ::: "memory");
    {
        LAS bf16* yl = (LAS bf16*)(slot + 1024);
#pragma unroll
        for (int ct = 0; ct < 8; ++ct)
#pragma unroll
            for (int g = 0; g < 8; ++g) yl[(2 * ct + bh) * LP + 16 * crow(g, h) + c] = (bf16)f2bf(acc[ct][g] * inv_norm);
    }
    __syncthreads();
#pragma unroll
    for (int i = 0; i < 8; ++i) { const int q = tid + 512 * i;
        const v4u xv = *(const v4u*)(X0 + (size_t)q * HY + ch0); unsigned xw[4] = {xv.x, xv.y, xv.z, xv.w}, ow[4];
#pragma unroll
        for (int k = 0; k < 4; ++k) { const float ya = bf2f(*(const LAS bf16*)(lds + (2 * k) * PSLOT + 1024 + 2 * q)), yb = bf2f(*(const LAS bf16*)(lds + (2 * k + 1) * PSLOT + 1024 + 2 * q));
            ow[k] = pk2(ya * bf2f((unsigned short)(xw[k] & 0xffffu)), yb * bf2f((unsigned short)(xw[k] >> 16))); }
        *(v4u*)(YM + (size_t)q * DM + ch0) = (v4u){ow[0], ow[1], ow[2], ow[3]}; }
    __syncthreads();
}
static_assert(4 * SLOT <= LDSCTL_OFF, "four channel slots fit in LDS");
}

__global__ void __launch_bounds__(512, 2) fwd_kernel(Args args) {
    extern __shared__ __attribute__((aligned(16))) unsigned char lds_raw[];
    LAS unsigned char* lds = (LAS unsigned char*)lds_raw;
    volatile LAS unsigned* MISC = (volatile LAS unsigned*)(lds + MISC_OFF);
    const int wave = __builtin_amdgcn_readfirstlane((int)threadIdx.x >> 6);
    const int G = gridDim.x; const int bx = blockIdx.x; const int vcu = (G % 8 == 0) ? (bx % 8) * (G / 8) + bx / 8 : bx;
    const int gw = vcu * 8 + wave, NGW = G * 8, NGT = G * 512;
#define FRESH() const int lane = fresh_lane(); const int tid = wave * 64 + lane; const int gt = vcu * 512 + tid; (void)gt
    unsigned char* ws = args.ws;
    gu32* ctl = (gu32*)(ws + WS_CTL);
    float* MODS = (float*)(ws + WS_MODS);
    float* X = args.out;
    float* STATS = (float*)(ws + WS_STATS);
    bf16* T = (bf16*)(ws + WS_T);
    bf16* HB = (bf16*)(ws + WS_H);
    for (int u = threadIdx.x; u < (LDS_BYTES - LDSCTL_OFF) / 4; u += 512) ((LAS unsigned*)(lds + LDSCTL_OFF))[u] = 0u;
    __syncthreads();
    XcdBarrier bar; bar.bar = (unsigned*)(ctl + CW_BAR) + args.li * XCD_BAR_WORDS; bar.x = 0; bar.st = nullptr;
    if (!MK_PER_PHASE) bar = xcd_barrier_post((unsigned*)(ctl + CW_BAR) + args.li * XCD_BAR_WORDS, MISC + 8);
    const int lo = args.ph_lo, hi = args.ph_hi;
#ifndef NO_CONV
#define NO_CONV 0
#endif
#ifndef NO_ATT
#define NO_ATT 0
#endif
#ifndef PHASE_MASK
#define PHASE_MASK 0x1FFFF
#endif
#define IN(k) ((((PHASE_MASK) >> (k)) & 1) && lo <= (k) && (k) < hi)
#define SPLIT_CNT(b) ((unsigned*)(ctl + CW_SPLIT + (args.li * 6 + (b)) * 16384))
#define SLABS(mib) ((float*)(ws + (size_t)(mib) * MiB))
#define SEAM(k) do { if (IN(k) && IN((k) + 1)) xcd_barrier(bar); } while (0)

    if (IN(0)) {
        FRESH();
        asm volatile("; ==== PHASE 0 ====");
        for (int it = bx; it < 192; it += G) {
            const int layer = it / 96, cb = it % 96, col = cb * 64 + lane;
            LAS float* sil = (LAS float*)lds; LAS float* red = (LAS float*)(lds + 12288);
            for (int i = tid; i < 3072; i += 512) { const int r = i >> 10, k = i & 1023; const float c = (r == 0) ? args.in[I_CCTX][k] : args.in[I_C][(r - 1) * DM + k]; sil[i] = c / (1.f + fexp(-c)); }
            __syncthreads();
            const float* W = args.in[layer ? I_ADA1_W : I_ADA0_W]; float a0 = 0.f, a1 = 0.f, a2 = 0.f;
#pragma unroll 8
            for (int kk = 0; kk < 128; ++kk) { const int k = wave * 128 + kk; const float w = W[(size_t)k * 6144 + col]; a0 += sil[k] * w; a1 += sil[1024 + k] * w; a2 += sil[2048 + k] * w; }
            red[(wave * 3 + 0) * 64 + lane] = a0; red[(wave * 3 + 1) * 64 + lane] = a1; red[(wave * 3 + 2) * 64 + lane] = a2;
            __syncthreads();
            if (tid < 192) { const int r = tid >> 6, l = tid & 63; float s = 0.f;
#pragma unroll
                for (int w = 0; w < 8; ++w) s += red[(w * 3 + r) * 64 + l];
                MODS[(size_t)(layer * 3 + r) * 6144 + cb * 64 + l] = s + args.in[layer ? I_ADA1_B : I_ADA0_B][cb * 64 + l]; }
            __syncthreads();
        }
        {
            LAS float* scr = (LAS float*)(lds + wave * 16384);
            for (int it = gw; it < WI_L0; it += NGW) weight_item(args, ws, scr, it, lane);
        }
        for (int i = gt; i < 2048 * 128; i += NGT) { const int kp = i >> 7, c8 = (i & 127) * 8; const int part = kp >> 10, kq = kp & 1023, g = kq >> 7, cp = kq & 127; unsigned w[4] = {0u, 0u, 0u, 0u};
            if ((c8 >> 7) == g) {
#pragma unroll
                for (int e = 0; e < 8; e += 2) { const float r0 = (float)((cp * ((c8 + e) & 127)) & 127) * (1.f / 128.f), r1 = (float)((cp * ((c8 + e + 1) & 127)) & 127) * (1.f / 128.f);
                    const float a = (part ? -__builtin_amdgcn_sinf(r0) : __builtin_amdgcn_cosf(r0)) * 0.08838834764831845f, b = (part ? -__builtin_amdgcn_sinf(r1) : __builtin_amdgcn_cosf(r1)) * 0.08838834764831845f;
                    w[e >> 1] = pk2(a, b); } }
            ((v4u*)(ws + WS_CBD))[i] = (v4u){w[0], w[1], w[2], w[3]}; }
        {
            const v4u z = {0u, 0u, 0u, 0u};
            for (int i = gt; i < 8192 + 16384 + MKV * 16; i += NGT) {
                if (i < 8192) ((v4u*)(ws + WS_WIN_T + (size_t)1984 * 2048))[i] = z;
                else if (i < 8192 + 16384) { const int j = i - 8192; *(v4u*)(ws + WS_KVUP_T + (size_t)(j >> 4) * 512 + 256 + (j & 15) * 16) = z; }
                else { const int j = i - 8192 - 16384; *(v4u*)(ws + WS_KVN + (size_t)(j >> 4) * 512 + 256 + (j & 15) * 16) = z; }
            }
        }
        for (int i = gt; i < 65536; i += NGT) { const int rho = i >> 8, l = i & 255; const int k = rho > 128 ? rho - 128 : rho; const float rev = (float)((k * l) & 255) * (1.f / 256.f);
            ((bf16*)(ws + WS_D256))[i] = (bf16)f2bf((rho > 128 ? __builtin_amdgcn_sinf(rev) : __builtin_amdgcn_cosf(rev)) * 0.0625f); }
        {
            float* H2 = (float*)(ws + WS_H2);
            const float* w1 = args.in[I_HFW1]; const float* w2 = args.in[I_HFW2];
            const float b1 = args.in[I_HFB1][lane], b2 = args.in[I_HFB2][lane], fr = args.in[I_HFFREQ][lane];
            for (int R = gw; R < LS + LP; R += NGW) {
                const int L = R < LS ? LS : LP, l = R < LS ? R : R - LS;
                const float t = (float)l / (float)(L - 1);
                const float wang = (6.283185307179586f * (float)l) / (float)L;
                const int j = lane & 15; const float band = 1e-4f + (float)j * ((15.0f - 1e-4f) / 15.0f);
                const float ang = wang * band, rev = ang * INV_2PI;
                const float zl = (lane < 16) ? fcos_rev(rev) : -fsin_rev(rev);
                float p1 = b1 + t * w1[lane];
#pragma unroll
                for (int i = 0; i < 32; ++i) p1 += __shfl(zl, i) * w1[(1 + i) * 64 + lane];
                const float h1 = sinf(fr * p1);
                float p2 = b2;
#pragma unroll 16
                for (int i = 0; i < 64; ++i) p2 += __shfl(h1, i) * w2[i * 64 + lane];
                H2[(size_t)R * 64 + lane] = sinf(fr * p2);
            }
        }
    }
    SEAM(0);

    if (IN(1)) {
        FRESH();
        asm volatile("; ==== PHASE 1 ====");
        for (int m = gw; m < MT; m += NGW) {
            const float* xr = m < NP ? args.in[I_XP] + (size_t)m * DM : args.in[I_XS] + (size_t)(m - NP) * DM;
            const float* md = MODS + (size_t)req_of_row(m) * 6144;
            f32x4 v[4]; load_row(xr, lane, v); adaln_store(v, md, md + 1024, HB + (size_t)m * DM, lane);
        }
        {
            const float* H2 = (const float*)(ws + WS_H2); const float* w3 = args.in[I_HFW3];
            LAS float* w3l = (LAS float*)(lds + wave * 16384);
            for (int it = gw; it < 68 * 32; it += NGW) {
                const int lb = it >> 5, cg = it & 31; const bool smp = lb < 64; const int L = smp ? LS : LP; const int l = (smp ? lb : lb - 64) * 64 + lane; const int R = lb * 64 + lane;
#pragma unroll
                for (int q = 0; q < 32; ++q) { const int o = 2 * q + (lane >> 5); w3l[(lane & 31) * 68 + o] = w3[o * 1024 + cg * 32 + (lane & 31)]; }
                float h2[64];
#pragma unroll
                for (int q = 0; q < 16; ++q) { const f32x4 x = ((const f32x4*)(H2 + (size_t)R * 64))[q]; h2[4 * q] = x[0]; h2[4 * q + 1] = x[1]; h2[4 * q + 2] = x[2]; h2[4 * q + 3] = x[3]; }
                LDS_WAIT(); asm volatile("" ::: "memory");
                const float t = (float)l / (float)(L - 1);
                float* FP = (float*)(ws + (smp ? WS_FPART_S : WS_FPART_P));
                float av[32];
#pragma unroll
                for (int cc = 0; cc < 32; ++cc) {
                    const int col = cg * 32 + cc, ch = col & 511, half = col >> 9;
                    float a = 0.f;
#pragma unroll
                    for (int q = 0; q < 16; ++q) { const f32x4 w4 = *(const LAS f32x4*)(w3l + cc * 68 + 4 * q); a += (h2[4 * q] * w4[0] + h2[4 * q + 1] * w4[1]) + (h2[4 * q + 2] * w4[2] + h2[4 * q + 3] * w4[3]); }
                    const float delta = fabsf(-3.0701134573253944f + (float)ch * ((-15.350567286626973f + 3.0701134573253944f) / 511.0f));
                    const float val = a * fexp(-t * delta);
                    if (smp) {
                        bf16* GRB = (bf16*)(ws + WS_FT_S) + (size_t)ch * 8192;
                        if (half == 0) GRB[LS - l] = (bf16)f2bf(val); else GRB[l == 0 ? 0 : LS + l] = (bf16)(l == 0 ? 0u : f2bf(val));
                    } else ((float*)(ws + WS_FT_P))[(size_t)col * LP + l] = val;
                    av[cc] = fabsf(val);
                }
#pragma unroll
                for (int o = 1; o < 64; o <<= 1) {
#pragma unroll
                    for (int cc = 0; cc < 32; ++cc) av[cc] += __shfl_xor(av[cc], o); }
                if (lane < 32) { float sel = av[0];
#pragma unroll
                    for (int cc = 1; cc < 32; ++cc) sel = (lane == cc) ? av[cc] : sel;
                    FP[(cg * 32 + lane) * (smp ? 64 : 4) + (smp ? lb : lb - 64)] = sel; }
                LDS_WAIT(); asm volatile("" ::: "memory");
            }
        }
    }
    SEAM(1);

    if (IN(2)) {
        FRESH();
        asm volatile("; ==== PHASE 2 ====");
        pg8::Gemm g{HB, (const bf16*)(ws + WS_WIN_T), MT, WINP, DM}; pg8::StaticOrder S; S.init((MT / 192) * 256, WINP, G, bx);
        EpiWin<3> E{(bf16*)(ws + WS_P), (float*)(ws + WS_ZS)};
        pg8::gemm_phase<EpiWin<3>, pg8::StaticOrder, PG8_ALIGN, PG8_SP2, 3>(lds, g, S, E, tid);
    }
    SEAM(2);

    if (IN(3)) {
        FRESH();
        asm volatile("; ==== PHASE 3 ====");
        const bf16* P = (const bf16*)(ws + WS_P);
        for (int it = bx; it < MT / 64; it += G) {
            const int m0 = it * 64; const bool smp = m0 >= NP; const int L = smp ? LS : LP; const int l0 = smp ? (m0 - NP) % LS : m0 % LP;
            const int seq = smp ? (m0 - NP) / LS : m0 / LP;
            const int c = tid;
            const float* cw = args.in[I_CONVW]; const float* cb = args.in[I_CONVB];
            float w[3][3], bb[3];
#pragma unroll
            for (int s = 0; s < 3; ++s) { bb[s] = cb[s * 512 + c];
#pragma unroll
                for (int k = 0; k < 3; ++k) w[s][k] = cw[k * 1536 + s * 512 + c]; }
            float prev[3], cur[3];
#pragma unroll
            for (int s = 0; s < 3; ++s) { prev[s] = (l0 > 0) ? bf2f(P[(size_t)(m0 - 1) * 1536 + s * 512 + c]) : 0.f; cur[s] = bf2f(P[(size_t)m0 * 1536 + s * 512 + c]); }
            LAS bf16* ut = (LAS bf16*)lds;
            bf16* X0 = (bf16*)(ws + WS_X0);
            for (int i0 = 0; i0 < 64; i0 += 8) {
                float nx[8][3];
#pragma unroll
                for (int i = 0; i < 8; ++i) { const bool has_next = (l0 + i0 + i + 1) < L;
#pragma unroll
                    for (int s = 0; s < 3; ++s) { const float v = bf2f(P[(size_t)(m0 + i0 + i + (has_next ? 1 : 0)) * 1536 + s * 512 + c]); nx[i][s] = has_next ? v : 0.f; } }
#pragma unroll
                for (int i = 0; i < 8; ++i) {
                    float y[3];
#pragma unroll
                    for (int s = 0; s < 3; ++s) y[s] = prev[s] * w[s][0] + cur[s] * w[s][1] + nx[i][s] * w[s][2] + bb[s];
                    X0[(size_t)(m0 + i0 + i) * 512 + c] = (bf16)f2bf(y[0]);
                    ut[c * 68 + i0 + i] = (bf16)f2bf(y[2] * y[1]);
#pragma unroll
                    for (int s = 0; s < 3; ++s) { prev[s] = cur[s]; cur[s] = nx[i][s]; }
                }
            }
            __syncthreads();
            bf16* UT = (bf16*)(ws + (smp ? WS_UT_S : WS_UT_P)) + (size_t)seq * 512 * L + l0;
            for (int q = tid; q < 512 * 16; q += 512) { const int ch = q >> 4, part = q & 15; const v2u v = *(const LAS v2u*)(ut + ch * 68 + part * 4); *(v2u*)(UT + (size_t)ch * L + part * 4) = v; }
            __syncthreads();
        }
        const float* ZS = (const float*)(ws + WS_ZS);
        bf16* QN = (bf16*)(ws + WS_QN); bf16* KVN = (bf16*)(ws + WS_KVN);
        for (int m = gw; m < MKV; m += NGW) {
            if (m < MT) {
                const bool smp = m >= NP; const int b = smp ? (m - NP) / LS : m / LP, key = smp ? (m - NP) % LS : m % LP;
                const f32x4 a0 = ((const f32x4*)(ZS + (size_t)m * 512))[2 * lane], a1 = ((const f32x4*)(ZS + (size_t)m * 512))[2 * lane + 1];
                float x[8] = {a0[0], a0[1], a0[2], a0[3], a1[0], a1[1], a1[2], a1[3]};
                float ss = 0.f;
                if (lane < 48) {
#pragma unroll
                    for (int i = 0; i < 8; ++i) ss += x[i] * x[i]; }
#pragma unroll
                for (int o = 1; o < 32; o <<= 1) ss += __shfl_xor(ss, o);
                if (lane < 32) {
                    const float r = __builtin_amdgcn_rsqf(ss * (1.f / QL) + RMS_EPS); const float* g = args.in[I_QNORM] + 8 * lane;
                    v4u w; w.x = pk2(x[0] * r * g[0], x[1] * r * g[1]); w.y = pk2(x[2] * r * g[2], x[3] * r * g[3]); w.z = pk2(x[4] * r * g[4], x[5] * r * g[5]); w.w = pk2(x[6] * r * g[6], x[7] * r * g[7]);
                    *(v4u*)(QN + (size_t)m * 256 + 8 * lane) = w;
                } else if (lane < 48) {
                    const int c0 = 8 * (lane - 32); const float r = __builtin_amdgcn_rsqf(ss * (1.f / KVL) + RMS_EPS); const float* g = args.in[I_KVNORM] + c0;
                    float y[8];
#pragma unroll
                    for (int i = 0; i < 8; ++i) y[i] = x[i] * r * g[i];
                    v4u w; w.x = pk2(y[0], y[1]); w.y = pk2(y[2], y[3]); w.z = pk2(y[4], y[5]); w.w = pk2(y[6], y[7]);
                    *(v4u*)(KVN + (size_t)m * 256 + c0) = w;
                    if (!smp) { float* o = args.out + OUT_CKV + (size_t)m * KVL + c0; *(f32x4*)o = (f32x4){y[0], y[1], y[2], y[3]}; *(f32x4*)(o + 4) = (f32x4){y[4], y[5], y[6], y[7]}; }
                }
                {
                    float y[8];
                    const int q = lane - 48; const int seg = (q >> 2) & 1; const bool second = (q & 2) != 0; const int j0 = 8 * (q & 1);
                    const float pf = (float)(seg == 0 ? (key >> 6) : (key & 63));
#pragma unroll
                    for (int i = 0; i < 8; ++i) { const float pr = __shfl_xor(x[i], 2);
                        if (smp) { const float inv = __builtin_amdgcn_exp2f(-(float)(j0 + i) * (13.287712379549449f / 16.0f)); const float rev = pf * inv * INV_2PI;
                            y[i] = x[i] * fcos_rev(rev) + (second ? pr : -pr) * fsin_rev(rev); }
                        else y[i] = x[i]; }
                    if (lane >= 48 && lane < 56) {
                        const int kk = 8 * q;
                        if (!smp) { float* o = args.out + OUT_CKR + (size_t)m * DROPE + kk; *(f32x4*)o = (f32x4){y[0], y[1], y[2], y[3]}; *(f32x4*)(o + 4) = (f32x4){y[4], y[5], y[6], y[7]}; }
                        v4u w; w.x = pk2(y[0], y[1]); w.y = pk2(y[2], y[3]); w.z = pk2(y[4], y[5]); w.w = pk2(y[6], y[7]);
                        bf16* kf = (bf16*)(ws + (smp ? WS_KF_S : WS_KF_P)); const int lk = smp ? LKS : LP;
#pragma unroll
                        for (int h = 0; h < NH; ++h) *(v4u*)(kf + ((size_t)(b * NH + h) * lk + key) * DQK + DNOPE + kk) = w;
                    }
                }
            } else {
                const int mm = m - MT, b = mm / PAST, j = mm % PAST;
                if (lane < 16) { const float* s = args.in[I_CKV] + (size_t)mm * KVL + 8 * lane;
                    v4u w; w.x = pk2(s[0], s[1]); w.y = pk2(s[2], s[3]); w.z = pk2(s[4], s[5]); w.w = pk2(s[6], s[7]); *(v4u*)(KVN + (size_t)m * 256 + 8 * lane) = w; }
                else if (lane < 24) { const int kk = 8 * (lane - 16); const float* s = args.in[I_CKR] + (size_t)mm * DROPE + kk;
                    v4u w; w.x = pk2(s[0], s[1]); w.y = pk2(s[2], s[3]); w.z = pk2(s[4], s[5]); w.w = pk2(s[6], s[7]);
                    bf16* kf = (bf16*)(ws + WS_KF_S);
#pragma unroll
                    for (int h = 0; h < NH; ++h) *(v4u*)(kf + ((size_t)(b * NH + h) * LKS + LS + j) * DQK + DNOPE + kk) = w; }
            }
        }
    }
    SEAM(3);

    if (IN(4)) {
        FRESH();
        asm volatile("; ==== PHASE 4 ====");
        int k256 = 256; asm volatile("" : "+s"(k256));
        { pg8::Gemm g{(const bf16*)(ws + WS_QN), (const bf16*)(ws + WS_QUP_T), MT, 768, k256}; pg8::StaticOrder S; S.init(MT, 768, G, bx);
          EpiStore E{(bf16*)(ws + WS_Q), 768};
          pg8::gemm_phase<EpiStore, pg8::StaticOrder, PG8_ALIGN, PG8_SP2>(lds, g, S, E, tid); }
        { int bx2 = (bx + 144) % G; asm volatile("" : "+s"(bx2)); const int lane2 = fresh_lane(); const int tid = wave * 64 + lane2;
          pg8::Gemm g{(const bf16*)(ws + WS_KVN), (const bf16*)(ws + WS_KVUP_T), MKV, 1024, k256}; pg8::StaticOrder S; S.init(MKV, 1024, G, bx2);
          EpiKV E{(bf16*)(ws + WS_KF_S), (bf16*)(ws + WS_KF_P), (bf16*)(ws + WS_V_S), (bf16*)(ws + WS_V_P)};
          pg8::gemm_phase<EpiKV, pg8::StaticOrder, PG8_ALIGN, PG8_SP2>(lds, g, S, E, tid); }
        { int bx3 = (bx + 88) % G; asm volatile("" : "+s"(bx3)); const int lane3 = fresh_lane(); const int tid = wave * 64 + lane3;
          pg8::Gemm g{(const bf16*)(ws + WS_W1T), (const bf16*)(ws + WS_CBD), DM, 2048, DM}; pg8::StaticOrder S; S.init(DM, 2048, G, bx3);
          EpiStore E{(bf16*)(ws + WS_WFOLD_T), 2048};
          pg8::gemm_phase<EpiStore, pg8::StaticOrder, PG8_ALIGN, PG8_SP2>(lds, g, S, E, tid); }
    }
    SEAM(4);

    if (IN(5)) {
        FRESH();
        asm volatile("; ==== PHASE 5 ====");
        constexpr int NA_S = 2 * BS * NH * (LS / 256), NC_S = HY / 4, NA_P = BP * NH, NC_P = HY / 8, NW_T = (WI_ALL - WI_L0) / 8, NITEM = NA_S + NC_S + NA_P + NC_P + NW_T;
        bf16* YM = HB;
        for (;;) {
            if (tid == 0) MISC[0] = __hip_atomic_fetch_add((unsigned*)(ctl + CW_Q + 64 * args.li), 1u, RLX_AGENT);
            __syncthreads();
            const int it = __builtin_amdgcn_readfirstlane((int)MISC[0]);
            __syncthreads();
            if (it >= NITEM) break;
            { const int cls = it < NA_S ? 0 : it < NA_S + NC_S ? 1 : it < NA_S + NC_S + NA_P ? 2 : it < NA_S + NC_S + NA_P + NC_P ? 3 : 4; if (!((args.mask >> cls) & 1)) continue; }
            const int lane = fresh_lane(); const int tid = wave * 64 + lane;
            const bool isA_S = it < NA_S, isA_P = (it >= NA_S + NC_S) && (it < NA_S + NC_S + NA_P);
            if (isA_S || isA_P) { if (!NO_ATT) {
                int b, h, row0, lk, pos0, koff = 0, nkeys; const bf16 *kf, *vv; float* part = nullptr; unsigned* cnt = nullptr;
                if (isA_S) { const int un = it >> 1, half = it & 1; b = un / (NH * 16); h = (un / 16) % NH; const int qb = un % 16; row0 = NP + b * LS + qb * 256; lk = LKS; pos0 = qb * 256; kf = (const bf16*)(ws + WS_KF_S); vv = (const bf16*)(ws + WS_V_S);
                    nkeys = LKS / 2; koff = half * (LKS / 2); part = (float*)(ws + WS_APART) + (size_t)un * APART_F; cnt = (unsigned*)(ctl + CW_ATT + args.li * 8192 + un * 64); }
                else { const int u = it - NA_S - NC_S; b = u / NH; h = u % NH; row0 = b * LP; lk = LP; pos0 = -1; kf = (const bf16*)(ws + WS_KF_P); vv = (const bf16*)(ws + WS_V_P); nkeys = LP; }
                att::attn_dense_body((const bf16*)(ws + WS_Q) + (size_t)row0 * 768 + h * DQK, kf + ((size_t)(b * NH + h) * lk + koff) * DQK, vv + ((size_t)(b * NH + h) * lk + koff) * DVH,
                                     YM + (size_t)row0 * DM + HY + h * DVH, nkeys, pos0, (LAS char*)lds, tid, part, cnt, MISC); }
            } else if (it < NA_S + NC_S) {
                hconv::item((const bf16*)(ws + WS_FT_S), (const bf16*)(ws + WS_UT_S), (const float*)(ws + WS_FPART_S), args.in[I_HFSKIP], (const bf16*)(ws + WS_X0), YM, (it - NA_S) * 4, lds, tid, lane, wave);
            } else if (it >= NA_S + NC_S + NA_P + NC_P) {
                LAS float* scr = (LAS float*)(lds + wave * 16384);
                weight_item(args, ws, scr, WI_L0 + (it - (NA_S + NC_S + NA_P + NC_P)) * 8 + wave, lane);
                __syncthreads();
            } else if (!NO_CONV) {
                hconv::prompt_item((const float*)(ws + WS_FT_P), (const bf16*)(ws + WS_UT_P), (const float*)(ws + WS_FPART_P), args.in[I_HFSKIP], (const bf16*)(ws + WS_X0), YM, (it - NA_S - NC_S - NA_P) * 8, lds, tid, lane, wave);
            }
        }
    }
    SEAM(5);

    if (IN(6)) {
        FRESH();
        asm volatile("; ==== PHASE 6 ====");
        pg8::Gemm g{HB, (const bf16*)(ws + WS_WOUT0_T), MT, DM, DM}; pg8::StaticOrder S; S.init((MT / 192) * 256, DM, G, bx);
        EpiRes<3, false> E{args.in[I_XP], args.in[I_XS], MODS + 2 * 1024, T, nullptr, nullptr, nullptr};
        pg8::gemm_phase<EpiRes<3, false>, pg8::StaticOrder, PG8_ALIGN, PG8_SP2, 3>(lds, g, S, E, tid);
    }
    SEAM(6);

    if (IN(7)) {
        FRESH();
        asm volatile("; ==== PHASE 7 ====");
        for (int m = gw; m < MT; m += NGW) {
            const float* md = MODS + (size_t)req_of_row(m) * 6144;
            f32x4 v[4]; load_row(T + (size_t)m * DM, lane, v); ln_affine(v, args.in[I_LN1G0], args.in[I_LN1B0], lane, STATS + 2 * m);
            adaln_store(v, md + 3 * 1024, md + 4 * 1024, HB + (size_t)m * DM, lane);
        }
    }
    SEAM(7);

    if (IN(8)) {
        FRESH();
        asm volatile("; ==== PHASE 8 ====");
        pg8::Gemm g{HB, (const bf16*)(ws + WS_W1_0), MT, FF, DM}; pg8::StaticOrder S; S.init(MT, FF, G, bx);
        EpiUp E{(bf16*)(ws + WS_HID)};
        pg8::gemm_phase<EpiUp, pg8::StaticOrder, PG8_ALIGN, PG8_SP2>(lds, g, S, E, tid);
    }
    SEAM(8);

    if (IN(9)) {
        FRESH();
        asm volatile("; ==== PHASE 9 ====");
        pg8::Gemm g{(const bf16*)(ws + WS_HID), (const bf16*)(ws + WS_W2_0), MT, DM, FF}; pg8::StaticOrder S; S.init((MT / 192) * 256, DM, G, bx);
        EpiRes<3, true> E{nullptr, nullptr, MODS + 5 * 1024, T, STATS, args.in[I_LN1G0], args.in[I_LN1B0]};
        pg8::gemm_phase<EpiRes<3, true>, pg8::StaticOrder, PG8_ALIGN, PG8_SP2, 3>(lds, g, S, E, tid);
    }
    SEAM(9);

    if (IN(10)) {
        FRESH();
        asm volatile("; ==== PHASE 10 ====");
        const float* MODS1 = MODS + 3 * 6144;
        for (int it = bx; it < MT / 32; it += G) {
            const int m0 = it * 32; const bool smp = m0 >= NP; const int L = smp ? LS : LP; const int l0 = smp ? (m0 - NP) % LS : m0 % LP; const int seq = smp ? (m0 - NP) / LS : m0 / LP;
            LAS bf16* ht = (LAS bf16*)lds;
            const float* md = MODS1 + (size_t)req_of_row(m0) * 6144;
            for (int rr = 0; rr < 4; ++rr) { const int i = wave * 4 + rr, m = m0 + i;
                f32x4 v[4]; load_row(T + (size_t)m * DM, lane, v); ln_affine(v, args.in[I_LN2G0], args.in[I_LN2B0], lane, STATS + 2 * m);
                float mean, rstd; row_stats(v, mean, rstd);
#pragma unroll
                for (int j = 0; j < 4; ++j) { const int c = 4 * lane + 256 * j; const f32x4 sc = *(const f32x4*)(md + 1024 + c), sh = *(const f32x4*)(md + c);
                    const f32x4 h = (v[j] - mean) * rstd * (sc + 1.0f) + sh;
#pragma unroll
                    for (int e = 0; e < 4; ++e) ht[(c + e) * 40 + i] = (bf16)f2bf(h[e]); }
            }
            __syncthreads();
            bf16* HT = HB + (smp ? (size_t)NP * DM + (size_t)seq * DM * LS : (size_t)seq * DM * LP) + l0;
            for (int q = tid; q < 1024 * 4; q += 512) { const int c = q >> 2, part = q & 3; const v4u v = *(const LAS v4u*)(ht + c * 40 + part * 8); *(v4u*)(HT + (size_t)c * L + part * 8) = v; }
            __syncthreads();
        }
        for (size_t i = gt; i < (size_t)LS * LS / 8; i += NGT) {
            const int rho = (int)(i >> 9), l8 = (int)(i & 511) * 8; const int k = rho > 2048 ? rho - 2048 : rho; unsigned w[4];
#pragma unroll
            for (int e = 0; e < 8; e += 2) { const float r0 = (float)((k * (l8 + e)) & 4095) * (1.f / 4096.f), r1 = (float)((k * (l8 + e + 1)) & 4095) * (1.f / 4096.f);
                const float a = (rho > 2048 ? __builtin_amdgcn_sinf(r0) : __builtin_amdgcn_cosf(r0)) * 0.015625f, b = (rho > 2048 ? __builtin_amdgcn_sinf(r1) : __builtin_amdgcn_cosf(r1)) * 0.015625f;
                w[e >> 1] = pk2(a, b); }
            ((v4u*)(ws + WS_D4096))[i] = (v4u){w[0], w[1], w[2], w[3]};
        }
    }
    SEAM(10);

    if (IN(11)) {
        FRESH();
        asm volatile("; ==== PHASE 11 ====");
        { pg8::Gemm g{(const bf16*)(ws + WS_D4096), HB + (size_t)NP * DM, LS, BS * DM, LS}; pg8::SplitOrder S; S.init(LS, BS * DM, LS, G, vcu, SLABS(200), SPLIT_CNT(3));
          EpiDft E{(bf16*)(ws + WS_UV), LS, NP};
          pg8::gemm_phase<EpiDft, pg8::SplitOrder, PG8_ALIGN, PG8_SP2>(lds, g, S, E, tid); }
        { int bx2 = (bx + 128) % G; asm volatile("" : "+s"(bx2)); const int lane2 = fresh_lane(); const int tid = wave * 64 + lane2;
          pg8::Gemm g{(const bf16*)(ws + WS_D256), HB, LP, BP * DM, LP}; pg8::StaticOrder S; S.init(LP, BP * DM, G, bx2);
          EpiDft E{(bf16*)(ws + WS_UV), LP, 0};
          pg8::gemm_phase<EpiDft, pg8::StaticOrder, PG8_ALIGN, PG8_SP2>(lds, g, S, E, tid); }
    }
    SEAM(11);

    if (IN(12)) {
        FRESH();
        asm volatile("; ==== PHASE 12 ====");
        pg8::Gemm g{(const bf16*)(ws + WS_UV), (const bf16*)(ws + WS_WFOLD_T), MT, DM, 2048}; pg8::StaticOrder S; S.init((MT / 192) * 256, DM, G, bx);
        EpiRes<3, true> E{nullptr, nullptr, MODS + 3 * 6144 + 2 * 1024, T, STATS, args.in[I_LN2G0], args.in[I_LN2B0]};
        pg8::gemm_phase<EpiRes<3, true>, pg8::StaticOrder, PG8_ALIGN, PG8_SP2, 3>(lds, g, S, E, tid);
    }
    SEAM(12);

    if (IN(13)) {
        FRESH();
        asm volatile("; ==== PHASE 13 ====");
        for (int m = gw; m < MT; m += NGW) {
            const float* md = MODS + 3 * 6144 + (size_t)req_of_row(m) * 6144;
            f32x4 v[4]; load_row(T + (size_t)m * DM, lane, v); ln_affine(v, args.in[I_LN1G1], args.in[I_LN1B1], lane, STATS + 2 * m);
            adaln_store(v, md + 3 * 1024, md + 4 * 1024, HB + (size_t)m * DM, lane);
        }
    }
    SEAM(13);

    if (IN(14)) {
        FRESH();
        asm volatile("; ==== PHASE 14 ====");
        pg8::Gemm g{HB, (const bf16*)(ws + WS_W1_1), MT, FF, DM}; pg8::StaticOrder S; S.init(MT, FF, G, bx);
        EpiUp E{(bf16*)(ws + WS_HID)};
        pg8::gemm_phase<EpiUp, pg8::StaticOrder, PG8_ALIGN, PG8_SP2>(lds, g, S, E, tid);
    }
    SEAM(14);

    if (IN(15)) {
        FRESH();
        asm volatile("; ==== PHASE 15 ====");
        pg8::Gemm g{(const bf16*)(ws + WS_HID), (const bf16*)(ws + WS_W2_1), MT, DM, FF}; pg8::StaticOrder S; S.init((MT / 192) * 256, DM, G, bx);
        EpiRes<3, true> E{nullptr, nullptr, MODS + 3 * 6144 + 5 * 1024, T, STATS, args.in[I_LN1G1], args.in[I_LN1B1]};
        pg8::gemm_phase<EpiRes<3, true>, pg8::StaticOrder, PG8_ALIGN, PG8_SP2, 3>(lds, g, S, E, tid);
    }
    SEAM(15);

    if (IN(16)) {
        FRESH();
        asm volatile("; ==== PHASE 16 ====");
        for (int m = gw; m < MT; m += NGW) {
            f32x4 v[4]; load_row(T + (size_t)m * DM, lane, v); ln_affine(v, args.in[I_LN2G1], args.in[I_LN2B1], lane); store_row(X + (size_t)m * DM, lane, v);
        }
    }
#undef IN
#undef SEAM
}

extern "C" void kernel_launch(void* const* d_in, const int* in_sizes, int n_in, void* d_out, int out_size, void* d_ws, size_t ws_size, hipStream_t stream) {
    static int grid = 0;
    if (grid == 0) {
        if (n_in != 38 || ws_size < WS_END) { fprintf(stderr, "kernel_launch: expected 38 inputs and >= %zu bytes of workspace; got %d, %zu\n", (size_t)WS_END, n_in, ws_size); grid = -1; return; }
        int dev = 0, cus = 0;
        if (hipGetDevice(&dev) != hipSuccess || hipDeviceGetAttribute(&cus, hipDeviceAttributeMultiprocessorCount, dev) != hipSuccess) { grid = -1; return; }
        if (hipFuncSetAttribute((const void*)fwd_kernel, hipFuncAttributeMaxDynamicSharedMemorySize, LDS_BYTES) != hipSuccess) { fprintf(stderr, "kernel_launch: hipFuncSetAttribute failed\n"); grid = -1; return; }
        int per_cu = 0;
        if (hipOccupancyMaxActiveBlocksPerMultiprocessor(&per_cu, (const void*)fwd_kernel, 512, LDS_BYTES) != hipSuccess || per_cu < 1) fprintf(stderr, "kernel_launch: occupancy query reports %d\n", per_cu);
        (void)hipGetLastError();
        grid = cus;
    }
    if (grid < 0) return;
    (void)hipMemsetAsync((char*)d_ws + WS_CTL, 0, CTL_ZERO_BYTES, stream);
    Args a{};
    for (int i = 0; i < 38; ++i) a.in[i] = (const float*)d_in[i];
    a.out = (float*)d_out; a.ws = (unsigned char*)d_ws;
#if MK_PER_PHASE
    for (int p = 0; p < NPHASE; ++p) { a.ph_lo = p; a.ph_hi = p + 1; a.li = 0; a.mask = 31; hipLaunchKernelGGL(fwd_kernel, dim3(grid), dim3(512), LDS_BYTES, stream, a); }
#elif defined(PROBE_A)
#ifndef PROBE_MASK5
#define PROBE_MASK5 31
#endif
    a.mask = 31; a.ph_lo = 0; a.ph_hi = PROBE_B; a.li = 0; hipLaunchKernelGGL(fwd_kernel, dim3(grid), dim3(512), LDS_BYTES, stream, a);
    a.mask = PROBE_MASK5; a.ph_lo = PROBE_A; a.ph_hi = NPHASE; a.li = 1; hipLaunchKernelGGL(fwd_kernel, dim3(grid), dim3(512), LDS_BYTES, stream, a);
#else
    a.ph_lo = 0; a.ph_hi = NPHASE; a.li = 0; a.mask = 31;
    hipLaunchKernelGGL(fwd_kernel, dim3(grid), dim3(512), LDS_BYTES, stream, a);
#endif
    const hipError_t le = hipPeekAtLastError();
    if (le != hipSuccess) fprintf(stderr, "kernel_launch: launch failed: %s\n", hipGetErrorName(le));
}
```

Before: 1.120 ms.

## Move Hyena filter projection onto MFMA GEMM and pack row-wise phases four rows per wave

Result: faster. 1.076 ms (-3.9%).

```diff
diff --git a/kernel.hip b/kernel.hip
--- a/kernel.hip
+++ b/kernel.hip
@@ -230,7 +230,7 @@
 constexpr size_t WS_CTL = 0, CTL_ZERO_BYTES = 1 * MiB;
 constexpr size_t WS_MODS = 1 * MiB;
 constexpr size_t WS_D256 = 1 * MiB + 256 * KiB;
-constexpr size_t WS_H2 = 1 * MiB + 512 * KiB;
+constexpr size_t WS_H2B = 86 * MiB, WS_W3T = 89 * MiB;
 constexpr size_t WS_FPART_S = 3 * MiB;
 constexpr size_t WS_FPART_P = 3 * MiB + 256 * KiB;
 constexpr size_t WS_STATS = 3 * MiB + 512 * KiB;
@@ -432,6 +432,36 @@
 #pragma unroll
                     for (int e = 0; e < 4; ++e) { const float x = fmaxf(a[e], 0.f), y = fmaxf(b[e], 0.f); a[e] = x * x; b[e] = y * y; }
                     *(u32x4*)(H + (size_t)row * FF + colt + bj * HALF) = pack8(a, b); } }
+    }
+};
+struct EpiFilt {
+    static constexpr bool PERM = true, AFTER_DRAIN = false;
+    bf16* GRB; float* FTP; float* FPS; float* FPP;
+    template <bool SL> __device__ __forceinline__ void run(const f32x4 (&acc)[2][2][4][2], const Unit& u, int wr, int wc, int fr, int fq, const float* slab) const {
+        int rl = wr * 64 + fr, clb = wc * 32 + 8 * fq; asm volatile("" : "+v"(rl), "+v"(clb));
+        const bool smp = u.pm < 16; const int L = smp ? LS : LP; const float invL1 = 1.f / (float)(L - 1);
+#pragma unroll
+        for (int bj = 0; bj < 2; ++bj) { const int col0 = u.pn * BM + bj * HALF + clb;
+            float asum[8];
+#pragma unroll
+            for (int e = 0; e < 8; ++e) asum[e] = 0.f;
+#pragma unroll
+            for (int ai = 0; ai < 2; ++ai)
+#pragma unroll
+                for (int m = 0; m < 4; ++m) { const int l = (smp ? u.pm * BM : 0) + rl + ai * HALF + m * 16; const float t = (float)l * invL1;
+                    const f32x4 a0 = acc[ai][bj][m][0], a1 = acc[ai][bj][m][1]; const float av[8] = {a0[0], a0[1], a0[2], a0[3], a1[0], a1[1], a1[2], a1[3]};
+#pragma unroll
+                    for (int e = 0; e < 8; ++e) { const int col = col0 + e, ch = col & 511, half = col >> 9;
+                        const float delta = fabsf(-3.0701134573253944f + (float)ch * ((-15.350567286626973f + 3.0701134573253944f) / 511.0f));
+                        const float val = av[e] * fexp(-t * delta); asum[e] += fabsf(val);
+                        if (smp) { bf16* g = GRB + (size_t)ch * 8192; if (half == 0) g[LS - l] = (bf16)f2bf(val); else g[l == 0 ? 0 : LS + l] = (bf16)(l == 0 ? 0u : f2bf(val)); }
+                        else FTP[(size_t)col * LP + l] = val; } }
+#pragma unroll
+            for (int e = 0; e < 8; ++e) { float v = asum[e]; v += __shfl_xor(v, 1); v += __shfl_xor(v, 2); v += __shfl_xor(v, 4); v += __shfl_xor(v, 8); asum[e] = v; }
+            if (fr == 0) {
+#pragma unroll
+                for (int e = 0; e < 8; ++e) { const int col = col0 + e; if (smp) FPS[col * 32 + u.pm * 2 + wr] = asum[e]; else FPP[col * 2 + wr] = asum[e]; } }
+        }
     }
 };
 struct EpiDft {
@@ -663,7 +693,7 @@
         *(v4u*)(WT + (size_t)(n0 + n) * ldk + k0 + 8 * c) = o; }
     LDS_WAIT(); asm volatile("" ::: "memory");
 }
-constexpr int WI_L0 = 992 + 96 + 64 + 512 + 2 * 2048 + 512, WI_ALL = WI_L0 + 2 * 2048;
+constexpr int WI_L0 = 992 + 96 + 64 + 512 + 2 * 2048 + 512 + 32, WI_ALL = WI_L0 + 2 * 2048;
 __device__ __forceinline__ void weight_item(const Args& args, unsigned char* ws, LAS float* scr, int idx, int lane) {
     constexpr int I0 = 992, I1 = 96, I2 = 64, I3 = 512, I4 = 2048;
     int r = idx, K, N, ldk; size_t off; const float* W;
@@ -674,7 +704,8 @@
     else if ((r -= I3) < I4) { W = args.in[I_W1_0]; K = 1024; N = 4096; ldk = 1024; off = WS_W1_0; }
     else if ((r -= I4) < I4) { W = args.in[I_W2_0]; K = 4096; N = 1024; ldk = 4096; off = WS_W2_0; }
     else if ((r -= I4) < I3) { W = args.in[I_WOUT1]; K = 1024; N = 1024; ldk = 1024; off = WS_W1T; }
-    else if ((r -= I3) < I4) { W = args.in[I_W1_1]; K = 1024; N = 4096; ldk = 1024; off = WS_W1_1; }
+    else if ((r -= I3) < 32) { W = args.in[I_HFW3]; K = 64; N = 1024; ldk = 256; off = WS_W3T; }
+    else if ((r -= 32) < I4) { W = args.in[I_W1_1]; K = 1024; N = 4096; ldk = 1024; off = WS_W1_1; }
     else { r -= I4; W = args.in[I_W2_1]; K = 4096; N = 1024; ldk = 4096; off = WS_W2_1; }
     transpose_item(W, K, N, (bf16*)(ws + off), ldk, scr, r, lane);
 }
@@ -707,6 +738,42 @@
     if (st && lane == 0) { st[0] = mean; st[1] = rstd; }
 #pragma unroll
     for (int j = 0; j < 4; ++j) { const int c = 4 * lane + 256 * j; v[j] = (v[j] - mean) * rstd * *(const f32x4*)(g + c) + *(const f32x4*)(b + c); }
+}
+__device__ __forceinline__ float grp16_sum(float v) { v += __shfl_xor(v, 1); v += __shfl_xor(v, 2); v += __shfl_xor(v, 4); v += __shfl_xor(v, 8); return v; }
+__device__ __forceinline__ void row16_stats(const f32x4 (&v)[16], float& mean, float& rstd) {
+    float s = 0.f;
+#pragma unroll
+    for (int j = 0; j < 16; ++j) s += (v[j][0] + v[j][1]) + (v[j][2] + v[j][3]);
+    mean = grp16_sum(s) * (1.f / DM); float q = 0.f;
+#pragma unroll
+    for (int j = 0; j < 16; ++j) { const f32x4 d = v[j] - mean; q += (d[0] * d[0] + d[1] * d[1]) + (d[2] * d[2] + d[3] * d[3]); }
+    rstd = __builtin_amdgcn_rsqf(grp16_sum(q) * (1.f / DM) + LN_EPS);
+}
+__device__ __forceinline__ void load_row16(const float* p, int cl, f32x4 (&v)[16]) {
+#pragma unroll
+    for (int j = 0; j < 16; ++j) v[j] = ((const f32x4*)p)[cl + 16 * j];
+}
+__device__ __forceinline__ void load_row16(const bf16* p, int cl, f32x4 (&v)[16]) {
+#pragma unroll
+    for (int j = 0; j < 16; ++j) { const v2u w = ((const v2u*)p)[cl + 16 * j]; v[j] = (f32x4){bf2f((unsigned short)(w.x & 0xffffu)), bf2f((unsigned short)(w.x >> 16)), bf2f((unsigned short)(w.y & 0xffffu)), bf2f((unsigned short)(w.y >> 16))}; }
+}
+__device__ __forceinline__ void adaln_store16(const f32x4 (&v)[16], const float* shift, const float* scale, bf16* hrow, int cl) {
+    float mean, rstd; row16_stats(v, mean, rstd);
+#pragma unroll
+    for (int j = 0; j < 16; ++j) { const int c = 4 * cl + 64 * j; const f32x4 sc = *(const f32x4*)(scale + c), sh = *(const f32x4*)(shift + c);
+        const f32x4 h = (v[j] - mean) * rstd * (sc + 1.0f) + sh;
+        v2u w; w.x = pk2(h[0], h[1]); w.y = pk2(h[2], h[3]); *(v2u*)(hrow + c) = w;
+        if ((j & 3) == 3) asm volatile("" ::: "memory"); }
+}
+__device__ __forceinline__ void ln_affine16(f32x4 (&v)[16], const float* g, const float* b, int cl, float* st = nullptr) {
+    float mean, rstd; row16_stats(v, mean, rstd);
+    if (st && cl == 0) { st[0] = mean; st[1] = rstd; }
+#pragma unroll
+    for (int j = 0; j < 16; ++j) { const int c = 4 * cl + 64 * j; v[j] = (v[j] - mean) * rstd * *(const f32x4*)(g + c) + *(const f32x4*)(b + c); if ((j & 3) == 3) asm volatile("" ::: "memory"); }
+}
+__device__ __forceinline__ void store_row16(float* p, int cl, const f32x4 (&v)[16]) {
+#pragma unroll
+    for (int j = 0; j < 16; ++j) ((f32x4*)p)[cl + 16 * j] = v[j];
 }
 __device__ __forceinline__ void store_row(float* p, int lane, const f32x4 (&v)[4]) {
 #pragma unroll
@@ -736,7 +803,7 @@
         const LAS unsigned char* bp = ubuf + b * UB + 16 * h + 4 * c1 + khalf * (129 * 32);
         const unsigned sh = 16u * (unsigned)c0;
         const int ch = ch0 + slot;
-        const float nsum = wave_sum(FP[ch * 64 + lane] + FP[(HY + ch) * 64 + lane]); const float inv_norm = 1.f / nsum; const float skn = skipv[ch] * nsum;
+        const float nsum = wave_sum(lane < 32 ? FP[ch * 32 + lane] + FP[(HY + ch) * 32 + lane] : 0.f); const float inv_norm = 1.f / nsum; const float skn = skipv[ch] * nsum;
         const LAS bf16* ul = (const LAS bf16*)(ubuf + b * UB + 32);
         f32x16 acc[8];
 #pragma unroll
@@ -825,7 +892,7 @@
     }
     asm volatile("s_waitcnt vmcnt(0) lgkmcnt(0)" ::: "memory");
     const int r = lane & 31, h = lane >> 5, c = r & 15, bh = r >> 4, c0 = c & 1, c1 = c >> 1; const unsigned sh = 16u * (unsigned)c0;
-    const float nsum = ((FP[ch * 4] + FP[ch * 4 + 1]) + (FP[ch * 4 + 2] + FP[ch * 4 + 3])) + ((FP[(HY + ch) * 4] + FP[(HY + ch) * 4 + 1]) + (FP[(HY + ch) * 4 + 2] + FP[(HY + ch) * 4 + 3]));
+    const float nsum = (FP[ch * 2] + FP[ch * 2 + 1]) + (FP[(HY + ch) * 2] + FP[(HY + ch) * 2 + 1]);
     const float inv_norm = 1.f / nsum, skn = skipv[ch] * nsum;
     const LAS unsigned char* ubuf = slot + 1024;
     f32x16 acc[8];
@@ -931,16 +998,17 @@
             ((v4u*)(ws + WS_CBD))[i] = (v4u){w[0], w[1], w[2], w[3]}; }
         {
             const v4u z = {0u, 0u, 0u, 0u};
-            for (int i = gt; i < 8192 + 16384 + MKV * 16; i += NGT) {
+            for (int i = gt; i < 8192 + 16384 + MKV * 16 + 1024 * 24; i += NGT) {
                 if (i < 8192) ((v4u*)(ws + WS_WIN_T + (size_t)1984 * 2048))[i] = z;
                 else if (i < 8192 + 16384) { const int j = i - 8192; *(v4u*)(ws + WS_KVUP_T + (size_t)(j >> 4) * 512 + 256 + (j & 15) * 16) = z; }
-                else { const int j = i - 8192 - 16384; *(v4u*)(ws + WS_KVN + (size_t)(j >> 4) * 512 + 256 + (j & 15) * 16) = z; }
+                else if (i < 8192 + 16384 + MKV * 16) { const int j = i - 8192 - 16384; *(v4u*)(ws + WS_KVN + (size_t)(j >> 4) * 512 + 256 + (j & 15) * 16) = z; }
+                else { const int j = i - 8192 - 16384 - MKV * 16; *(v4u*)(ws + WS_W3T + (size_t)(j / 24) * 512 + 128 + (j % 24) * 16) = z; }
             }
         }
         for (int i = gt; i < 65536; i += NGT) { const int rho = i >> 8, l = i & 255; const int k = rho > 128 ? rho - 128 : rho; const float rev = (float)((k * l) & 255) * (1.f / 256.f);
             ((bf16*)(ws + WS_D256))[i] = (bf16)f2bf((rho > 128 ? __builtin_amdgcn_sinf(rev) : __builtin_amdgcn_cosf(rev)) * 0.0625f); }
         {
-            float* H2 = (float*)(ws + WS_H2);
+            bf16* H2B = (bf16*)(ws + WS_H2B);
             const float* w1 = args.in[I_HFW1]; const float* w2 = args.in[I_HFW2];
             const float b1 = args.in[I_HFB1][lane], b2 = args.in[I_HFB2][lane], fr = args.in[I_HFFREQ][lane];
             for (int R = gw; R < LS + LP; R += NGW) {
@@ -957,7 +1025,9 @@
                 float p2 = b2;
 #pragma unroll 16
                 for (int i = 0; i < 64; ++i) p2 += __shfl(h1, i) * w2[i * 64 + lane];
-                H2[(size_t)R * 64 + lane] = sinf(fr * p2);
+                const float h2 = sinf(fr * p2);
+                { const float a = __shfl(h2, 4 * (lane & 15)), b = __shfl(h2, 4 * (lane & 15) + 1), c = __shfl(h2, 4 * (lane & 15) + 2), d = __shfl(h2, 4 * (lane & 15) + 3);
+                  v2u w; w.x = lane < 16 ? pk2(a, b) : 0u; w.y = lane < 16 ? pk2(c, d) : 0u; ((v2u*)(H2B + (size_t)R * 256))[lane] = w; }
             }
         }
     }
@@ -966,49 +1036,17 @@
     if (IN(1)) {
         FRESH();
         asm volatile("; ==== PHASE 1 ====");
-        for (int m = gw; m < MT; m += NGW) {
+        for (int m4 = gw * 4; m4 < MT; m4 += NGW * 4) { const int m = m4 + (lane >> 4); int cl = lane & 15; asm volatile("" : "+v"(cl));
             const float* xr = m < NP ? args.in[I_XP] + (size_t)m * DM : args.in[I_XS] + (size_t)(m - NP) * DM;
             const float* md = MODS + (size_t)req_of_row(m) * 6144;
-            f32x4 v[4]; load_row(xr, lane, v); adaln_store(v, md, md + 1024, HB + (size_t)m * DM, lane);
+            f32x4 v[16]; load_row16(xr, cl, v); adaln_store16(v, md, md + 1024, HB + (size_t)m * DM, cl);
         }
         {
-            const float* H2 = (const float*)(ws + WS_H2); const float* w3 = args.in[I_HFW3];
-            LAS float* w3l = (LAS float*)(lds + wave * 16384);
-            for (int it = gw; it < 68 * 32; it += NGW) {
-                const int lb = it >> 5, cg = it & 31; const bool smp = lb < 64; const int L = smp ? LS : LP; const int l = (smp ? lb : lb - 64) * 64 + lane; const int R = lb * 64 + lane;
-#pragma unroll
-                for (int q = 0; q < 32; ++q) { const int o = 2 * q + (lane >> 5); w3l[(lane & 31) * 68 + o] = w3[o * 1024 + cg * 32 + (lane & 31)]; }
-                float h2[64];
-#pragma unroll
-                for (int q = 0; q < 16; ++q) { const f32x4 x = ((const f32x4*)(H2 + (size_t)R * 64))[q]; h2[4 * q] = x[0]; h2[4 * q + 1] = x[1]; h2[4 * q + 2] = x[2]; h2[4 * q + 3] = x[3]; }
-                LDS_WAIT(); asm volatile("" ::: "memory");
-                const float t = (float)l / (float)(L - 1);
-                float* FP = (float*)(ws + (smp ? WS_FPART_S : WS_FPART_P));
-                float av[32];
-#pragma unroll
-                for (int cc = 0; cc < 32; ++cc) {
-                    const int col = cg * 32 + cc, ch = col & 511, half = col >> 9;
-                    float a = 0.f;
-#pragma unroll
-                    for (int q = 0; q < 16; ++q) { const f32x4 w4 = *(const LAS f32x4*)(w3l + cc * 68 + 4 * q); a += (h2[4 * q] * w4[0] + h2[4 * q + 1] * w4[1]) + (h2[4 * q + 2] * w4[2] + h2[4 * q + 3] * w4[3]); }
-                    const float delta = fabsf(-3.0701134573253944f + (float)ch * ((-15.350567286626973f + 3.0701134573253944f) / 511.0f));
-                    const float val = a * fexp(-t * delta);
-                    if (smp) {
-                        bf16* GRB = (bf16*)(ws + WS_FT_S) + (size_t)ch * 8192;
-                        if (half == 0) GRB[LS - l] = (bf16)f2bf(val); else GRB[l == 0 ? 0 : LS + l] = (bf16)(l == 0 ? 0u : f2bf(val));
-                    } else ((float*)(ws + WS_FT_P))[(size_t)col * LP + l] = val;
-                    av[cc] = fabsf(val);
-                }
-#pragma unroll
-                for (int o = 1; o < 64; o <<= 1) {
-#pragma unroll
-                    for (int cc = 0; cc < 32; ++cc) av[cc] += __shfl_xor(av[cc], o); }
-                if (lane < 32) { float sel = av[0];
-#pragma unroll
-                    for (int cc = 1; cc < 32; ++cc) sel = (lane == cc) ? av[cc] : sel;
-                    FP[(cg * 32 + lane) * (smp ? 64 : 4) + (smp ? lb : lb - 64)] = sel; }
-                LDS_WAIT(); asm volatile("" ::: "memory");
-            }
+            int k256 = 256; asm volatile("" : "+s"(k256));
+            pg8::Gemm g{(const bf16*)(ws + WS_H2B), (const bf16*)(ws + WS_W3T), LS + LP, 1024, k256}; pg8::StaticOrder S; S.init(LS + LP, 1024, G, (bx + 64) % G);
+            EpiFilt E{(bf16*)(ws + WS_FT_S), (float*)(ws + WS_FT_P), (float*)(ws + WS_FPART_S), (float*)(ws + WS_FPART_P)};
+            const int lane2 = fresh_lane(); const int tid = wave * 64 + lane2;
+            pg8::gemm_phase<EpiFilt, pg8::StaticOrder, PG8_ALIGN, PG8_SP2>(lds, g, S, E, tid);
         }
     }
     SEAM(1);
@@ -1029,35 +1067,42 @@
         for (int it = bx; it < MT / 64; it += G) {
             const int m0 = it * 64; const bool smp = m0 >= NP; const int L = smp ? LS : LP; const int l0 = smp ? (m0 - NP) % LS : m0 % LP;
             const int seq = smp ? (m0 - NP) / LS : m0 / LP;
-            const int c = tid;
+            const int c8 = (tid & 63) * 8, ts = tid >> 6, tb = m0 + ts * 8, lb = l0 + ts * 8;
             const float* cw = args.in[I_CONVW]; const float* cb = args.in[I_CONVB];
-            float w[3][3], bb[3];
-#pragma unroll
-            for (int s = 0; s < 3; ++s) { bb[s] = cb[s * 512 + c];
-#pragma unroll
-                for (int k = 0; k < 3; ++k) w[s][k] = cw[k * 1536 + s * 512 + c]; }
-            float prev[3], cur[3];
-#pragma unroll
-            for (int s = 0; s < 3; ++s) { prev[s] = (l0 > 0) ? bf2f(P[(size_t)(m0 - 1) * 1536 + s * 512 + c]) : 0.f; cur[s] = bf2f(P[(size_t)m0 * 1536 + s * 512 + c]); }
             LAS bf16* ut = (LAS bf16*)lds;
             bf16* X0 = (bf16*)(ws + WS_X0);
-            for (int i0 = 0; i0 < 64; i0 += 8) {
-                float nx[8][3];
-#pragma unroll
-                for (int i = 0; i < 8; ++i) { const bool has_next = (l0 + i0 + i + 1) < L;
-#pragma unroll
-                    for (int s = 0; s < 3; ++s) { const float v = bf2f(P[(size_t)(m0 + i0 + i + (has_next ? 1 : 0)) * 1536 + s * 512 + c]); nx[i][s] = has_next ? v : 0.f; } }
-#pragma unroll
-                for (int i = 0; i < 8; ++i) {
-                    float y[3];
-#pragma unroll
-                    for (int s = 0; s < 3; ++s) y[s] = prev[s] * w[s][0] + cur[s] * w[s][1] + nx[i][s] * w[s][2] + bb[s];
-                    X0[(size_t)(m0 + i0 + i) * 512 + c] = (bf16)f2bf(y[0]);
-                    ut[c * 68 + i0 + i] = (bf16)f2bf(y[2] * y[1]);
-#pragma unroll
-                    for (int s = 0; s < 3; ++s) { prev[s] = cur[s]; cur[s] = nx[i][s]; }
+            float x1v[8][8];
+#pragma unroll
+            for (int sa = 0; sa < 3; ++sa) {
+                v4u rr[1][10];
+#pragma unroll
+                for (int r = 0; r < 10; ++r) { const int lp = lb - 1 + r; const bool ok = lp >= 0 && lp < L;
+                    const v4u v = *(const v4u*)(P + (size_t)(tb - 1 + r + (ok ? 0 : (r == 0 ? 1 : -1))) * 1536 + sa * 512 + c8); rr[0][r] = ok ? v : (v4u){0u, 0u, 0u, 0u}; }
+                float w[3][8], bb[8];
+#pragma unroll
+                for (int k = 0; k < 3; ++k) { const f32x4 wa = *(const f32x4*)(cw + k * 1536 + sa * 512 + c8), wb = *(const f32x4*)(cw + k * 1536 + sa * 512 + c8 + 4);
+                    w[k][0] = wa[0]; w[k][1] = wa[1]; w[k][2] = wa[2]; w[k][3] = wa[3]; w[k][4] = wb[0]; w[k][5] = wb[1]; w[k][6] = wb[2]; w[k][7] = wb[3]; }
+                { const f32x4 ba = *(const f32x4*)(cb + sa * 512 + c8), bc = *(const f32x4*)(cb + sa * 512 + c8 + 4); bb[0] = ba[0]; bb[1] = ba[1]; bb[2] = ba[2]; bb[3] = ba[3]; bb[4] = bc[0]; bb[5] = bc[1]; bb[6] = bc[2]; bb[7] = bc[3]; }
+#pragma unroll
+                for (int i = 0; i < 8; ++i) { float y[8];
+#pragma unroll
+                    for (int e = 0; e < 8; ++e) { const int wd = e >> 1, hi = e & 1;
+                        const unsigned u0 = rr[0][i][wd], u1 = rr[0][i + 1][wd], u2 = rr[0][i + 2][wd];
+                        const float p0 = bf2f((unsigned short)(hi ? u0 >> 16 : u0 & 0xffffu)), p1 = bf2f((unsigned short)(hi ? u1 >> 16 : u1 & 0xffffu)), p2 = bf2f((unsigned short)(hi ? u2 >> 16 : u2 & 0xffffu));
+                        y[e] = p0 * w[0][e] + p1 * w[1][e] + p2 * w[2][e] + bb[e]; }
+                    if (sa == 0) { v4u o; o.x = pk2(y[0], y[1]); o.y = pk2(y[2], y[3]); o.z = pk2(y[4], y[5]); o.w = pk2(y[6], y[7]); *(v4u*)(X0 + (size_t)(tb + i) * 512 + c8) = o; }
+                    else if (sa == 1) {
+#pragma unroll
+                        for (int e = 0; e < 8; ++e) x1v[i][e] = y[e]; }
+                    else {
+#pragma unroll
+                        for (int e = 0; e < 8; ++e) x1v[i][e] *= y[e]; }
                 }
             }
+#pragma unroll
+            for (int e = 0; e < 8; ++e)
+#pragma unroll
+                for (int i = 0; i < 8; i += 2) *(LAS unsigned*)(ut + (c8 + e) * 68 + ts * 8 + i) = pk2(x1v[i][e], x1v[i + 1][e]);
             __syncthreads();
             bf16* UT = (bf16*)(ws + (smp ? WS_UT_S : WS_UT_P)) + (size_t)seq * 512 * L + l0;
             for (int q = tid; q < 512 * 16; q += 512) { const int ch = q >> 4, part = q & 15; const v2u v = *(const LAS v2u*)(ut + ch * 68 + part * 4); *(v2u*)(UT + (size_t)ch * L + part * 4) = v; }
@@ -1065,57 +1110,48 @@
         }
         const float* ZS = (const float*)(ws + WS_ZS);
         bf16* QN = (bf16*)(ws + WS_QN); bf16* KVN = (bf16*)(ws + WS_KVN);
-        for (int m = gw; m < MKV; m += NGW) {
-            if (m < MT) {
+        for (int m4 = gw * 4; m4 < MKV; m4 += NGW * 4) {
+            const int m = m4 + (lane >> 4); int cl = lane & 15; asm volatile("" : "+v"(cl));
+            if (m4 < MT) {
                 const bool smp = m >= NP; const int b = smp ? (m - NP) / LS : m / LP, key = smp ? (m - NP) % LS : m % LP;
-                const f32x4 a0 = ((const f32x4*)(ZS + (size_t)m * 512))[2 * lane], a1 = ((const f32x4*)(ZS + (size_t)m * 512))[2 * lane + 1];
-                float x[8] = {a0[0], a0[1], a0[2], a0[3], a1[0], a1[1], a1[2], a1[3]};
-                float ss = 0.f;
-                if (lane < 48) {
-#pragma unroll
-                    for (int i = 0; i < 8; ++i) ss += x[i] * x[i]; }
-#pragma unroll
-                for (int o = 1; o < 32; o <<= 1) ss += __shfl_xor(ss, o);
-                if (lane < 32) {
-                    const float r = __builtin_amdgcn_rsqf(ss * (1.f / QL) + RMS_EPS); const float* g = args.in[I_QNORM] + 8 * lane;
-                    v4u w; w.x = pk2(x[0] * r * g[0], x[1] * r * g[1]); w.y = pk2(x[2] * r * g[2], x[3] * r * g[3]); w.z = pk2(x[4] * r * g[4], x[5] * r * g[5]); w.w = pk2(x[6] * r * g[6], x[7] * r * g[7]);
-                    *(v4u*)(QN + (size_t)m * 256 + 8 * lane) = w;
-                } else if (lane < 48) {
-                    const int c0 = 8 * (lane - 32); const float r = __builtin_amdgcn_rsqf(ss * (1.f / KVL) + RMS_EPS); const float* g = args.in[I_KVNORM] + c0;
-                    float y[8];
-#pragma unroll
-                    for (int i = 0; i < 8; ++i) y[i] = x[i] * r * g[i];
-                    v4u w; w.x = pk2(y[0], y[1]); w.y = pk2(y[2], y[3]); w.z = pk2(y[4], y[5]); w.w = pk2(y[6], y[7]);
-                    *(v4u*)(KVN + (size_t)m * 256 + c0) = w;
-                    if (!smp) { float* o = args.out + OUT_CKV + (size_t)m * KVL + c0; *(f32x4*)o = (f32x4){y[0], y[1], y[2], y[3]}; *(f32x4*)(o + 4) = (f32x4){y[4], y[5], y[6], y[7]}; }
-                }
+                f32x4 v[7];
+#pragma unroll
+                for (int j = 0; j < 7; ++j) v[j] = ((const f32x4*)(ZS + (size_t)m * 512))[cl + 16 * j];
+                float sq = 0.f, sk = 0.f;
+#pragma unroll
+                for (int j = 0; j < 4; ++j) sq += (v[j][0] * v[j][0] + v[j][1] * v[j][1]) + (v[j][2] * v[j][2] + v[j][3] * v[j][3]);
+#pragma unroll
+                for (int j = 4; j < 6; ++j) sk += (v[j][0] * v[j][0] + v[j][1] * v[j][1]) + (v[j][2] * v[j][2] + v[j][3] * v[j][3]);
+                const float rq = __builtin_amdgcn_rsqf(grp16_sum(sq) * (1.f / QL) + RMS_EPS), rk = __builtin_amdgcn_rsqf(grp16_sum(sk) * (1.f / KVL) + RMS_EPS);
+#pragma unroll
+                for (int j = 0; j < 4; ++j) { const int c = 4 * cl + 64 * j; const f32x4 g = *(const f32x4*)(args.in[I_QNORM] + c); const f32x4 y = v[j] * rq * g;
+                    v2u w; w.x = pk2(y[0], y[1]); w.y = pk2(y[2], y[3]); *(v2u*)(QN + (size_t)m * 256 + c) = w; }
+#pragma unroll
+                for (int j = 4; j < 6; ++j) { const int c = 4 * cl + 64 * (j - 4); const f32x4 g = *(const f32x4*)(args.in[I_KVNORM] + c); const f32x4 y = v[j] * rk * g;
+                    v2u w; w.x = pk2(y[0], y[1]); w.y = pk2(y[2], y[3]); *(v2u*)(KVN + (size_t)m * 256 + c) = w;
+                    if (!smp) *(f32x4*)(args.out + OUT_CKV + (size_t)m * KVL + c) = y; }
                 {
-                    float y[8];
-                    const int q = lane - 48; const int seg = (q >> 2) & 1; const bool second = (q & 2) != 0; const int j0 = 8 * (q & 1);
-                    const float pf = (float)(seg == 0 ? (key >> 6) : (key & 63));
-#pragma unroll
-                    for (int i = 0; i < 8; ++i) { const float pr = __shfl_xor(x[i], 2);
-                        if (smp) { const float inv = __builtin_amdgcn_exp2f(-(float)(j0 + i) * (13.287712379549449f / 16.0f)); const float rev = pf * inv * INV_2PI;
-                            y[i] = x[i] * fcos_rev(rev) + (second ? pr : -pr) * fsin_rev(rev); }
-                        else y[i] = x[i]; }
-                    if (lane >= 48 && lane < 56) {
-                        const int kk = 8 * q;
-                        if (!smp) { float* o = args.out + OUT_CKR + (size_t)m * DROPE + kk; *(f32x4*)o = (f32x4){y[0], y[1], y[2], y[3]}; *(f32x4*)(o + 4) = (f32x4){y[4], y[5], y[6], y[7]}; }
-                        v4u w; w.x = pk2(y[0], y[1]); w.y = pk2(y[2], y[3]); w.z = pk2(y[4], y[5]); w.w = pk2(y[6], y[7]);
-                        bf16* kf = (bf16*)(ws + (smp ? WS_KF_S : WS_KF_P)); const int lk = smp ? LKS : LP;
-#pragma unroll
-                        for (int h = 0; h < NH; ++h) *(v4u*)(kf + ((size_t)(b * NH + h) * lk + key) * DQK + DNOPE + kk) = w;
-                    }
+                    const int seg = cl >> 3; const bool second = (cl & 4) != 0; const int j0 = 4 * (cl & 3);
+                    const float pf = (float)(seg == 0 ? (key >> 6) : (key & 63)); f32x4 y = v[6];
+#pragma unroll
+                    for (int e = 0; e < 4; ++e) { const float pr = __shfl_xor(v[6][e], 4);
+                        if (smp) { const float inv = __builtin_amdgcn_exp2f(-(float)(j0 + e) * (13.287712379549449f / 16.0f)); const float rev = pf * inv * INV_2PI;
+                            y[e] = v[6][e] * fcos_rev(rev) + (second ? pr : -pr) * fsin_rev(rev); } }
+                    const int kk = 4 * cl;
+                    if (!smp) *(f32x4*)(args.out + OUT_CKR + (size_t)m * DROPE + kk) = y;
+                    v2u w; w.x = pk2(y[0], y[1]); w.y = pk2(y[2], y[3]);
+                    bf16* kf = (bf16*)(ws + (smp ? WS_KF_S : WS_KF_P)); const int lk = smp ? LKS : LP;
+#pragma unroll
+                    for (int h = 0; h < NH; ++h) *(v2u*)(kf + ((size_t)(b * NH + h) * lk + key) * DQK + DNOPE + kk) = w;
                 }
             } else {
-                const int mm = m - MT, b = mm / PAST, j = mm % PAST;
-                if (lane < 16) { const float* s = args.in[I_CKV] + (size_t)mm * KVL + 8 * lane;
-                    v4u w; w.x = pk2(s[0], s[1]); w.y = pk2(s[2], s[3]); w.z = pk2(s[4], s[5]); w.w = pk2(s[6], s[7]); *(v4u*)(KVN + (size_t)m * 256 + 8 * lane) = w; }
-                else if (lane < 24) { const int kk = 8 * (lane - 16); const float* s = args.in[I_CKR] + (size_t)mm * DROPE + kk;
-                    v4u w; w.x = pk2(s[0], s[1]); w.y = pk2(s[2], s[3]); w.z = pk2(s[4], s[5]); w.w = pk2(s[6], s[7]);
-                    bf16* kf = (bf16*)(ws + WS_KF_S);
-#pragma unroll
-                    for (int h = 0; h < NH; ++h) *(v4u*)(kf + ((size_t)(b * NH + h) * LKS + LS + j) * DQK + DNOPE + kk) = w; }
+                const int mm = m - MT, b = mm / PAST, jj = mm % PAST;
+#pragma unroll
+                for (int j = 0; j < 2; ++j) { const int c = 4 * cl + 64 * j; const f32x4 y = *(const f32x4*)(args.in[I_CKV] + (size_t)mm * KVL + c); v2u w; w.x = pk2(y[0], y[1]); w.y = pk2(y[2], y[3]); *(v2u*)(KVN + (size_t)m * 256 + c) = w; }
+                { const int kk = 4 * cl; const f32x4 y = *(const f32x4*)(args.in[I_CKR] + (size_t)mm * DROPE + kk); v2u w; w.x = pk2(y[0], y[1]); w.y = pk2(y[2], y[3]);
+                  bf16* kf = (bf16*)(ws + WS_KF_S);
+#pragma unroll
+                  for (int h = 0; h < NH; ++h) *(v2u*)(kf + ((size_t)(b * NH + h) * LKS + LS + jj) * DQK + DNOPE + kk) = w; }
             }
         }
     }
@@ -1185,10 +1221,10 @@
     if (IN(7)) {
         FRESH();
         asm volatile("; ==== PHASE 7 ====");
-        for (int m = gw; m < MT; m += NGW) {
+        for (int m4 = gw * 4; m4 < MT; m4 += NGW * 4) { const int m = m4 + (lane >> 4); int cl = lane & 15; asm volatile("" : "+v"(cl));
             const float* md = MODS + (size_t)req_of_row(m) * 6144;
-            f32x4 v[4]; load_row(T + (size_t)m * DM, lane, v); ln_affine(v, args.in[I_LN1G0], args.in[I_LN1B0], lane, STATS + 2 * m);
-            adaln_store(v, md + 3 * 1024, md + 4 * 1024, HB + (size_t)m * DM, lane);
+            f32x4 v[16]; load_row16(T + (size_t)m * DM, cl, v); ln_affine16(v, args.in[I_LN1G0], args.in[I_LN1B0], cl, STATS + 2 * m);
+            adaln_store16(v, md + 3 * 1024, md + 4 * 1024, HB + (size_t)m * DM, cl);
         }
     }
     SEAM(7);
@@ -1219,14 +1255,15 @@
             const int m0 = it * 32; const bool smp = m0 >= NP; const int L = smp ? LS : LP; const int l0 = smp ? (m0 - NP) % LS : m0 % LP; const int seq = smp ? (m0 - NP) / LS : m0 / LP;
             LAS bf16* ht = (LAS bf16*)lds;
             const float* md = MODS1 + (size_t)req_of_row(m0) * 6144;
-            for (int rr = 0; rr < 4; ++rr) { const int i = wave * 4 + rr, m = m0 + i;
-                f32x4 v[4]; load_row(T + (size_t)m * DM, lane, v); ln_affine(v, args.in[I_LN2G0], args.in[I_LN2B0], lane, STATS + 2 * m);
-                float mean, rstd; row_stats(v, mean, rstd);
-#pragma unroll
-                for (int j = 0; j < 4; ++j) { const int c = 4 * lane + 256 * j; const f32x4 sc = *(const f32x4*)(md + 1024 + c), sh = *(const f32x4*)(md + c);
+            { const int i = wave * 4 + (lane >> 4), m = m0 + i; int cl = lane & 15; asm volatile("" : "+v"(cl));
+                f32x4 v[16]; load_row16(T + (size_t)m * DM, cl, v); ln_affine16(v, args.in[I_LN2G0], args.in[I_LN2B0], cl, STATS + 2 * m);
+                float mean, rstd; row16_stats(v, mean, rstd);
+#pragma unroll
+                for (int j = 0; j < 16; ++j) { const int c = 4 * cl + 64 * j; const f32x4 sc = *(const f32x4*)(md + 1024 + c), sh = *(const f32x4*)(md + c);
                     const f32x4 h = (v[j] - mean) * rstd * (sc + 1.0f) + sh;
 #pragma unroll
-                    for (int e = 0; e < 4; ++e) ht[(c + e) * 40 + i] = (bf16)f2bf(h[e]); }
+                    for (int e = 0; e < 4; ++e) ht[(c + e) * 40 + i] = (bf16)f2bf(h[e]);
+                    if ((j & 3) == 3) asm volatile("" ::: "memory"); }
             }
             __syncthreads();
             bf16* HT = HB + (smp ? (size_t)NP * DM + (size_t)seq * DM * LS : (size_t)seq * DM * LP) + l0;
@@ -1269,10 +1306,10 @@
     if (IN(13)) {
         FRESH();
         asm volatile("; ==== PHASE 13 ====");
-        for (int m = gw; m < MT; m += NGW) {
+        for (int m4 = gw * 4; m4 < MT; m4 += NGW * 4) { const int m = m4 + (lane >> 4); int cl = lane & 15; asm volatile("" : "+v"(cl));
             const float* md = MODS + 3 * 6144 + (size_t)req_of_row(m) * 6144;
-            f32x4 v[4]; load_row(T + (size_t)m * DM, lane, v); ln_affine(v, args.in[I_LN1G1], args.in[I_LN1B1], lane, STATS + 2 * m);
-            adaln_store(v, md + 3 * 1024, md + 4 * 1024, HB + (size_t)m * DM, lane);
+            f32x4 v[16]; load_row16(T + (size_t)m * DM, cl, v); ln_affine16(v, args.in[I_LN1G1], args.in[I_LN1B1], cl, STATS + 2 * m);
+            adaln_store16(v, md + 3 * 1024, md + 4 * 1024, HB + (size_t)m * DM, cl);
         }
     }
     SEAM(13);
@@ -1298,8 +1335,8 @@
     if (IN(16)) {
         FRESH();
         asm volatile("; ==== PHASE 16 ====");
-        for (int m = gw; m < MT; m += NGW) {
-            f32x4 v[4]; load_row(T + (size_t)m * DM, lane, v); ln_affine(v, args.in[I_LN2G1], args.in[I_LN2B1], lane); store_row(X + (size_t)m * DM, lane, v);
+        for (int m4 = gw * 4; m4 < MT; m4 += NGW * 4) { const int m = m4 + (lane >> 4); int cl = lane & 15; asm volatile("" : "+v"(cl));
+            f32x4 v[16]; load_row16(T + (size_t)m * DM, cl, v); ln_affine16(v, args.in[I_LN2G1], args.in[I_LN2B1], cl); store_row16(X + (size_t)m * DM, cl, v);
         }
     }
 #undef IN
@@ -1325,6 +1362,9 @@
     a.out = (float*)d_out; a.ws = (unsigned char*)d_ws;
 #if MK_PER_PHASE
     for (int p = 0; p < NPHASE; ++p) { a.ph_lo = p; a.ph_hi = p + 1; a.li = 0; a.mask = 31; hipLaunchKernelGGL(fwd_kernel, dim3(grid), dim3(512), LDS_BYTES, stream, a); }
+#elif defined(PROBE_PREFIX)
+    a.mask = 31; a.ph_lo = 0; a.ph_hi = PROBE_PREFIX; a.li = 0; hipLaunchKernelGGL(fwd_kernel, dim3(grid), dim3(512), LDS_BYTES, stream, a);
+    a.mask = 31; a.ph_lo = 0; a.ph_hi = NPHASE; a.li = 1; hipLaunchKernelGGL(fwd_kernel, dim3(grid), dim3(512), LDS_BYTES, stream, a);
 #elif defined(PROBE_A)
 #ifndef PROBE_MASK5
 #define PROBE_MASK5 31
```
